# Kernel tuning notes

Hardware: AMD Instinct MI355X
Metric: run time of the kernel (lower is better)

Reference implementation:

```python
"""Hybrid chunk-causal streaming encoder trunk: DEPTH interleaved residual layers.

Layer i uses token mixer (i mod 2): 0 = Mamba-2 SSD mixer, 1 = differential attention.
Every layer is followed by a gated ConvFFN channel mixer. All sub-layers are pre-RMSNorm residual.

Inputs:
  x         (BATCH, SEQ, D_MODEL) float32  residual stream
  positions (BATCH, SEQ) int32             absolute frame positions (stream offset + index)
  plus per-layer parameters (see setup_inputs)
Output:
  (BATCH, SEQ, D_MODEL) float32
"""
import math
import jax, jax.numpy as jnp
from jax import lax

D_MODEL = 1024
BATCH = 8
SEQ = 2048
DEPTH = 4

CHUNK = 64
N_MIXERS = 2
N_SSD_LAYERS = (DEPTH + 1) // 2
N_ATTN_LAYERS = DEPTH // 2
EPS = 1e-6

SSD_EXPAND = 2
SSD_D_INNER = SSD_EXPAND * D_MODEL
SSD_HEAD_DIM = 64
SSD_HEADS = SSD_D_INNER // SSD_HEAD_DIM
SSD_GROUPS = 4
SSD_HEADS_PER_GROUP = SSD_HEADS // SSD_GROUPS
SSD_STATE = 128
SSD_CONV = 4
SSD_CONV_CH = SSD_D_INNER + 2 * SSD_GROUPS * SSD_STATE
SSD_IN = SSD_D_INNER + SSD_CONV_CH + SSD_HEADS

ATTN_HEADS = 8
ATTN_HEAD_DIM = D_MODEL // ATTN_HEADS // 2
ATTN_V_DIM = 2 * ATTN_HEAD_DIM
ATTN_IN = 3 * D_MODEL
ROPE_THETA = 500000.0
ROPE_DIM = ATTN_HEAD_DIM // 4
Q_BLOCK = 128

D_FF = 2816
FFN_CONV = 3


def rmsnorm(x, g):
    xf = x.astype(jnp.float32)
    y = xf * lax.rsqrt(jnp.mean(xf * xf, axis=-1, keepdims=True) + EPS)
    return (y * g).astype(x.dtype)


def causal_dwconv(x, w, b):
    k_width = w.shape[0]
    s = x.shape[1]
    xp = jnp.pad(x, ((0, 0), (k_width - 1, 0), (0, 0)))
    y = b
    for k in range(k_width):
        y = y + w[k] * xp[:, k:k + s]
    return y


def rope_tables(positions):
    inv_freq = ROPE_THETA ** (-jnp.arange(0, ROPE_DIM, 2, dtype=jnp.float32) / ROPE_DIM)
    ang = positions.astype(jnp.float32)[..., None] * inv_freq
    return jnp.cos(ang), jnp.sin(ang)


def apply_partial_rope(t, cos, sin):
    half = ROPE_DIM // 2
    c = cos[:, :, None, None, :]
    s = sin[:, :, None, None, :]
    tf = t.astype(jnp.float32)
    x1, x2, rest = tf[..., :half], tf[..., half:ROPE_DIM], tf[..., ROPE_DIM:]
    out = jnp.concatenate([x1 * c - x2 * s, x2 * c + x1 * s, rest], axis=-1)
    return out.astype(t.dtype)


def ssd_mixer(xn, in_w, conv_w, conv_b, dt_bias, a_log, d_skip, norm_g, out_w):
    b, s, _ = xn.shape
    nc = s // CHUNK
    G, R, P, N = SSD_GROUPS, SSD_HEADS_PER_GROUP, SSD_HEAD_DIM, SSD_STATE
    proj = xn @ in_w
    z = proj[..., :SSD_D_INNER]
    xbc = proj[..., SSD_D_INNER:SSD_D_INNER + SSD_CONV_CH]
    dt = proj[..., SSD_D_INNER + SSD_CONV_CH:]
    xbc = jax.nn.silu(causal_dwconv(xbc, conv_w, conv_b))
    xs = xbc[..., :SSD_D_INNER].reshape(b, nc, CHUNK, G, R, P)
    Bm = xbc[..., SSD_D_INNER:SSD_D_INNER + G * N].reshape(b, nc, CHUNK, G, N)
    Cm = xbc[..., SSD_D_INNER + G * N:].reshape(b, nc, CHUNK, G, N)
    dt = jax.nn.softplus(dt + dt_bias).reshape(b, nc, CHUNK, G, R)
    a = -jnp.exp(a_log).reshape(G, R)
    dA = (dt * a).transpose(0, 3, 4, 1, 2)
    x_dt = xs * dt[..., None]
    a_cs = jnp.cumsum(dA, axis=-1)
    seg = a_cs[..., :, None] - a_cs[..., None, :]
    tril = jnp.tril(jnp.ones((CHUNK, CHUNK), dtype=bool))
    lmat = jnp.where(tril, jnp.exp(jnp.where(tril, seg, -jnp.inf)), 0.0)
    cb = jnp.einsum("bclgn,bcsgn->bgcls", Cm, Bm)
    y_diag = jnp.einsum("bgrcls,bcsgrp->bclgrp", cb[:, :, None] * lmat, x_dt)
    decay = jnp.exp(a_cs[..., -1:] - a_cs)
    states = jnp.einsum("bclgn,bgrcl,bclgrp->cbgrpn", Bm, decay, x_dt)
    chunk_decay = jnp.exp(a_cs[..., -1]).transpose(3, 0, 1, 2)

    def step(h, inp):
        st, dec = inp
        return dec[..., None, None] * h + st, h

    _, h_in = lax.scan(step, jnp.zeros_like(states[0]), (states, chunk_decay))
    y_off = jnp.einsum("bclgn,cbgrpn,bgrcl->bclgrp", Cm, h_in, jnp.exp(a_cs))
    y = y_diag + y_off + xs * d_skip.reshape(G, R)[:, :, None]
    y = y.reshape(b, s, SSD_D_INNER)
    yg = (y * jax.nn.silu(z)).reshape(b, s, G, SSD_D_INNER // G)
    yg = rmsnorm(yg, 1.0).reshape(b, s, SSD_D_INNER) * norm_g
    return yg.astype(xn.dtype) @ out_w


def diff_attention(xn, cos, sin, in_w, q_norm_g, k_norm_g, lq1, lk1, lq2, lk2,
                   subln_g, out_w, lambda_init):
    b, s, _ = xn.shape
    H, HD = ATTN_HEADS, ATTN_HEAD_DIM
    proj = xn @ in_w
    q = proj[..., :D_MODEL].reshape(b, s, H, 2, HD)
    k = proj[..., D_MODEL:2 * D_MODEL].reshape(b, s, H, 2, HD)
    v = proj[..., 2 * D_MODEL:].reshape(b, s, H, ATTN_V_DIM)
    q = apply_partial_rope(rmsnorm(q, q_norm_g), cos, sin)
    k = apply_partial_rope(rmsnorm(k, k_norm_g), cos, sin)
    lam = (jnp.exp(jnp.sum(lq1.astype(jnp.float32) * lk1.astype(jnp.float32)))
           - jnp.exp(jnp.sum(lq2.astype(jnp.float32) * lk2.astype(jnp.float32)))
           + lambda_init)
    scale = 1.0 / math.sqrt(HD)
    outs = []
    for blk in range(s // Q_BLOCK):
        q0, q1 = blk * Q_BLOCK, (blk + 1) * Q_BLOCK
        qb = q[:, q0:q1]
        kc = k[:, :q1]
        vc = v[:, :q1]
        sc = jnp.einsum("bqhcd,bkhcd->bhcqk", qb, kc).astype(jnp.float32) * scale
        q_chunk = (q0 + jnp.arange(Q_BLOCK)) // CHUNK
        k_chunk = jnp.arange(q1) // CHUNK
        allowed = k_chunk[None, :] <= q_chunk[:, None]
        sc = jnp.where(allowed, sc, -jnp.inf)
        p = jax.nn.softmax(sc, axis=-1)
        attn = p[:, :, 0] - lam * p[:, :, 1]
        outs.append(jnp.einsum("bhqk,bkhe->bqhe", attn.astype(v.dtype), vc))
    o = jnp.concatenate(outs, axis=1)
    o = rmsnorm(o, subln_g) * (1.0 - lambda_init)
    return o.reshape(b, s, H * ATTN_V_DIM).astype(xn.dtype) @ out_w


def conv_ffn(xn, up_w, conv_w, conv_b, down_w):
    h = causal_dwconv(xn @ up_w, conv_w, conv_b)
    g, u = h[..., :D_FF], h[..., D_FF:]
    return (jax.nn.silu(g) * u) @ down_w


def setup_inputs(seed: int = 0) -> dict:
    key = jax.random.key(seed)
    ks = jax.random.split(key, 32)
    f32 = jnp.float32

    def nrm(k, shape, std):
        return jax.random.normal(k, shape, f32) * std

    def gain(k, shape):
        return 1.0 + 0.05 * jax.random.normal(k, shape, f32)

    out_scale = 1.0 / math.sqrt(2 * DEPTH)
    x = jax.random.normal(ks[0], (BATCH, SEQ, D_MODEL), f32)
    start = jax.random.randint(ks[1], (BATCH,), 0, 64) * CHUNK
    positions = (start[:, None] + jnp.arange(SEQ)[None, :]).astype(jnp.int32)
    dt0 = jnp.exp(jax.random.uniform(ks[6], (N_SSD_LAYERS, SSD_HEADS), f32,
                                     math.log(0.001), math.log(0.1)))
    return {
        "x": x,
        "positions": positions,
        "norm_mix_g": gain(ks[2], (DEPTH, D_MODEL)),
        "norm_ffn_g": gain(ks[3], (DEPTH, D_MODEL)),
        "ssd_in_w": nrm(ks[4], (N_SSD_LAYERS, D_MODEL, SSD_IN), D_MODEL ** -0.5),
        "ssd_conv_w": nrm(ks[5], (N_SSD_LAYERS, SSD_CONV, SSD_CONV_CH), SSD_CONV ** -0.5),
        "ssd_conv_b": nrm(ks[7], (N_SSD_LAYERS, SSD_CONV_CH), 0.02),
        "ssd_dt_bias": dt0 + jnp.log(-jnp.expm1(-dt0)),
        "ssd_a_log": jnp.log(jax.random.uniform(ks[8], (N_SSD_LAYERS, SSD_HEADS), f32, 1.0, 16.0)),
        "ssd_d": gain(ks[9], (N_SSD_LAYERS, SSD_HEADS)),
        "ssd_norm_g": gain(ks[10], (N_SSD_LAYERS, SSD_D_INNER)),
        "ssd_out_w": nrm(ks[11], (N_SSD_LAYERS, SSD_D_INNER, D_MODEL), SSD_D_INNER ** -0.5 * out_scale),
        "attn_in_w": nrm(ks[12], (N_ATTN_LAYERS, D_MODEL, ATTN_IN), D_MODEL ** -0.5),
        "attn_q_norm_g": gain(ks[13], (N_ATTN_LAYERS, ATTN_HEAD_DIM)),
        "attn_k_norm_g": gain(ks[14], (N_ATTN_LAYERS, ATTN_HEAD_DIM)),
        "attn_lq1": nrm(ks[15], (N_ATTN_LAYERS, ATTN_HEAD_DIM), 0.1),
        "attn_lk1": nrm(ks[16], (N_ATTN_LAYERS, ATTN_HEAD_DIM), 0.1),
        "attn_lq2": nrm(ks[17], (N_ATTN_LAYERS, ATTN_HEAD_DIM), 0.1),
        "attn_lk2": nrm(ks[18], (N_ATTN_LAYERS, ATTN_HEAD_DIM), 0.1),
        "attn_subln_g": gain(ks[19], (N_ATTN_LAYERS, ATTN_V_DIM)),
        "attn_out_w": nrm(ks[20], (N_ATTN_LAYERS, D_MODEL, D_MODEL), D_MODEL ** -0.5 * out_scale),
        "ffn_up_w": nrm(ks[21], (DEPTH, D_MODEL, 2 * D_FF), D_MODEL ** -0.5),
        "ffn_conv_w": nrm(ks[22], (DEPTH, FFN_CONV, 2 * D_FF), FFN_CONV ** -0.5),
        "ffn_conv_b": nrm(ks[23], (DEPTH, 2 * D_FF), 0.02),
        "ffn_down_w": nrm(ks[24], (DEPTH, D_FF, D_MODEL), D_FF ** -0.5 * out_scale),
    }


def reference(x, positions, norm_mix_g, norm_ffn_g,
              ssd_in_w, ssd_conv_w, ssd_conv_b, ssd_dt_bias, ssd_a_log, ssd_d,
              ssd_norm_g, ssd_out_w,
              attn_in_w, attn_q_norm_g, attn_k_norm_g, attn_lq1, attn_lk1,
              attn_lq2, attn_lk2, attn_subln_g, attn_out_w,
              ffn_up_w, ffn_conv_w, ffn_conv_b, ffn_down_w):
    cos, sin = rope_tables(positions)
    for i in range(DEPTH):
        j = i // N_MIXERS
        h = rmsnorm(x, norm_mix_g[i])
        if i % N_MIXERS == 0:
            x = x + ssd_mixer(h, ssd_in_w[j], ssd_conv_w[j], ssd_conv_b[j],
                              ssd_dt_bias[j], ssd_a_log[j], ssd_d[j],
                              ssd_norm_g[j], ssd_out_w[j])
        else:
            lambda_init = 0.8 - 0.6 * math.exp(-0.3 * i)
            x = x + diff_attention(h, cos, sin, attn_in_w[j], attn_q_norm_g[j],
                                   attn_k_norm_g[j], attn_lq1[j], attn_lk1[j],
                                   attn_lq2[j], attn_lk2[j], attn_subln_g[j],
                                   attn_out_w[j], lambda_init)
        h = rmsnorm(x, norm_ffn_g[i])
        x = x + conv_ffn(h, ffn_up_w[i], ffn_conv_w[i], ffn_conv_b[i], ffn_down_w[i])
    return x
```

## Files before the change

kernel.hip:

```cpp
#include <hip/hip_runtime.h>
#include <stdint.h>
#include <math.h>
#include <cstdio>
__device__ __forceinline__ int hw_lane_() { unsigned m = ~0u; asm volatile("" : "+s"(m)); return (int)__builtin_amdgcn_mbcnt_hi(m, __builtin_amdgcn_mbcnt_lo(m, 0u)); }
#define HW_LANE() hw_lane_()
template <int CTRL> __device__ __forceinline__ float xl_dpp(float v) { return __builtin_bit_cast(float, __builtin_amdgcn_mov_dpp(__builtin_bit_cast(int, v), CTRL, 0xF, 0xF, true)); }
__device__ __forceinline__ float xl_swap16_sum(float v) { const auto r = __builtin_amdgcn_permlane16_swap(__builtin_bit_cast(unsigned, v), __builtin_bit_cast(unsigned, v), false, false); const unsigned r0 = r[0], r1 = r[1]; return __builtin_bit_cast(float, r0) + __builtin_bit_cast(float, r1); }
__device__ __forceinline__ float xl_swap32_sum(float v) { const auto r = __builtin_amdgcn_permlane32_swap(__builtin_bit_cast(unsigned, v), __builtin_bit_cast(unsigned, v), false, false); const unsigned r0 = r[0], r1 = r[1]; return __builtin_bit_cast(float, r0) + __builtin_bit_cast(float, r1); }
__device__ __forceinline__ float xl_swap16_max(float v) { const auto r = __builtin_amdgcn_permlane16_swap(__builtin_bit_cast(unsigned, v), __builtin_bit_cast(unsigned, v), false, false); const unsigned r0 = r[0], r1 = r[1]; return fmaxf(__builtin_bit_cast(float, r0), __builtin_bit_cast(float, r1)); }
__device__ __forceinline__ float xl_swap32_max(float v) { const auto r = __builtin_amdgcn_permlane32_swap(__builtin_bit_cast(unsigned, v), __builtin_bit_cast(unsigned, v), false, false); const unsigned r0 = r[0], r1 = r[1]; return fmaxf(__builtin_bit_cast(float, r0), __builtin_bit_cast(float, r1)); }
__device__ __forceinline__ float xl_xor16(float v, bool odd16) { const auto r = __builtin_amdgcn_permlane16_swap(__builtin_bit_cast(unsigned, v), __builtin_bit_cast(unsigned, v), false, false); const unsigned r0 = r[0], r1 = r[1]; return __builtin_bit_cast(float, odd16 ? r0 : r1); }
__device__ __forceinline__ float xl_sum4(float v) { v += xl_dpp<0xB1>(v); v += xl_dpp<0x4E>(v); return v; }
__device__ __forceinline__ float xl_sum8(float v) { v = xl_sum4(v); v += xl_dpp<0x141>(v); return v; }
__device__ __forceinline__ float xl_sum16(float v) { v = xl_sum8(v); v += xl_dpp<0x140>(v); return v; }
__device__ __forceinline__ float xl_sum64(float v) { v = xl_sum16(v); v = xl_swap16_sum(v); return xl_swap32_sum(v); }
__device__ __forceinline__ float xl_max64(float v) { v = fmaxf(v, xl_dpp<0xB1>(v)); v = fmaxf(v, xl_dpp<0x4E>(v)); v = fmaxf(v, xl_dpp<0x141>(v)); v = fmaxf(v, xl_dpp<0x140>(v)); v = xl_swap16_max(v); return xl_swap32_max(v); }
__device__ __forceinline__ float xl_scan64(float v) {
    v += xl_dpp<0x111>(v); v += xl_dpp<0x112>(v); v += xl_dpp<0x114>(v); v += xl_dpp<0x118>(v);
    v += __builtin_bit_cast(float, __builtin_amdgcn_update_dpp(0, __builtin_bit_cast(int, v), 0x142, 0xA, 0xF, false));
    v += __builtin_bit_cast(float, __builtin_amdgcn_update_dpp(0, __builtin_bit_cast(int, v), 0x143, 0xC, 0xF, false));
    return v;
}
#ifndef RES_F16
#define RES_F16 1
#endif
#ifndef PG8_SP2
#define PG8_SP2 1
#endif
namespace pg8 {
#define PG8_LAS __attribute__((address_space(3)))
typedef unsigned short bf16_t;
typedef short bf16x8 __attribute__((ext_vector_type(8)));
typedef float f32x4 __attribute__((ext_vector_type(4)));
typedef unsigned u32x4 __attribute__((ext_vector_type(4)));
typedef unsigned u32x2 __attribute__((ext_vector_type(2)));
constexpr int BM = 256, BK = 64, HALF = 128, HTB = HALF * BK * 2  , STAGE_BYTES = 8 * HTB, NXCD = 8, WGM = 8;

__host__ __device__ __forceinline__ int lds_byte(int r, int c) { const int st = (r >> 4) * 2 + (c >> 5), rr = r & 15, cc = c & 31, ob = rr * 64 + cc * 2; return st * 1024 + (ob ^ (((ob >> 9) & 1) << 5)); }
__host__ __device__ __forceinline__ void stage_rc(int b, int& R, int& C) { const int st = b / 1024, sb = b % 1024, swz = sb ^ (((sb >> 9) & 1) << 5); R = (st >> 1) * 16 + swz / 64; C = (st & 1) * 32 + (swz % 64) / 2; }
__host__ __device__ __forceinline__ int perm32(int rho) { const int n = rho >> 4, i = rho & 15; return 8 * (i >> 2) + 4 * n + (i & 3); }

typedef _Float16 f16x8 __attribute__((ext_vector_type(8)));
template <bool F16> __device__ __forceinline__ f32x4 mma16(bf16x8 a, bf16x8 b, f32x4 c) {
    if constexpr (F16) return __builtin_amdgcn_mfma_f32_16x16x32_f16(__builtin_bit_cast(f16x8, a), __builtin_bit_cast(f16x8, b), c, 0, 0, 0);
    else return __builtin_amdgcn_mfma_f32_16x16x32_bf16(a, b, c, 0, 0, 0);
}
struct Unit { int pm, pn; };
struct Gemm { const bf16_t* A; const bf16_t* Bt; int lda, K, a_stride, a_off; };

struct StaticOrder {
    int nM, nN, nwg, G, c;
    __host__ __device__ void init(int nM_, int nN_, int G_, int c_) { nM = nM_; nN = nN_; nwg = nM * nN; G = G_; c = c_; }
    __host__ __device__ bool next(int i, Unit& u) const {
        const long L = (long)i * G + c; if (L >= nwg) return false;
        int wgid = (int)L; { const int q = nwg / NXCD, r = nwg % NXCD, xcd = wgid % NXCD, off = wgid / NXCD; wgid = (xcd < r ? xcd * (q + 1) : r * (q + 1) + (xcd - r) * q) + off; }
        const int nig = WGM * nN, gid = wgid / nig, fm = gid * WGM, gsz = (nM - fm) < WGM ? (nM - fm) : WGM;
        u.pm = fm + ((wgid % nig) % gsz); u.pn = (wgid % nig) / gsz; return true;
    }
};

__device__ __forceinline__ unsigned cvt_pk_bf16(float lo, float hi) { unsigned r; asm volatile("v_cvt_pk_bf16_f32 %0, %1, %2" : "=v"(r) : "v"(lo), "v"(hi)); return r; }

template <class Epi, class Sched>
__device__ __forceinline__ void gemm_phase(PG8_LAS unsigned char* lds, PG8_LAS unsigned char* elds, const Gemm g, const Sched& S, const Epi& E, const int wave_s) {
    int tid = wave_s * 64 + HW_LANE(); asm volatile("" : "+v"(tid));
    const int wid = __builtin_amdgcn_readfirstlane(tid >> 6), lane = tid & 63, wr = wid >> 2, wc = wid & 3, fr = lane & 15, fq = lane >> 4;
    const int K = g.K, nt = K / BK, lda = g.lda;
    unsigned voffA[2], voffB[2]; int aoff, boff;
#define PG8_LANECONST() do { int t_ = wave_s * 64 + HW_LANE(); asm volatile("" : "+v"(t_)); const int fr_ = t_ & 15, fq_ = (t_ >> 4) & 3; \
        _Pragma("unroll") for (int i = 0; i < 2; ++i) { int R, C; stage_rc(t_ * 16 + i * 8192, R, C); const int Rb = Epi::PERM ? ((R & ~31) + perm32(R & 31)) : R; \
            const int Ra = Epi::ROWIL ? ((R & ~63) | ((R & 15) << 2) | ((R >> 4) & 3)) : R;     \
            voffA[i] = (unsigned)(Ra * lda + C) * 2u; voffB[i] = (unsigned)(Rb * K + C) * 2u; } \
        aoff = lds_byte(wr * 64 + fr_, fq_ * 8); boff = lds_byte(wc * 32 + fr_, fq_ * 8); } while (0)
    PG8_LANECONST();
    const size_t kstep = (size_t)(BK * 2);
    const size_t hstepA = (size_t)HALF * lda * 2, hstepB = (size_t)HALF * K * 2;
    const size_t tstepB = 2 * hstepB;
    const unsigned ldsw = (unsigned)wid * 1024u;
#define PG8_SA(b, h) (((b) * 2 + (h)) * HTB)
#define PG8_SB(b, h) ((4 + (b) * 2 + (h)) * HTB)
#define PG8_STAGE(bufoff, gbase, voff) do { _Pragma("unroll") for (int _i = 0; _i < 2; ++_i) \
        __builtin_amdgcn_global_load_lds((const unsigned*)((const char*)(gbase) + (voff)[_i]), (PG8_LAS unsigned*)(lds + (bufoff) + ldsw + _i * 8192), 16, 0, 0); } while (0)
#define PG8_LDA(dst, b, h) do { _Pragma("unroll") for (int m = 0; m < 4; ++m) _Pragma("unroll") for (int k = 0; k < 2; ++k) dst[m][k] = *(const PG8_LAS bf16x8*)(lds + PG8_SA(b, h) + aoff + m * 2048 + k * 1024); } while (0)
#define PG8_LDB(dst, b, h) do { _Pragma("unroll") for (int n = 0; n < 2; ++n) _Pragma("unroll") for (int k = 0; k < 2; ++k) dst[n][k] = *(const PG8_LAS bf16x8*)(lds + PG8_SB(b, h) + boff + n * 2048 + k * 1024); } while (0)
#define PG8_MMA(ai, bj, At, Bt) do { __builtin_amdgcn_s_setprio(1); _Pragma("unroll") for (int m = 0; m < 4; ++m) _Pragma("unroll") for (int n = 0; n < 2; ++n) _Pragma("unroll") for (int k = 0; k < 2; ++k) \
        acc[ai][bj][m][n] = mma16<Epi::AF16>(Bt[n][k], At[m][k], acc[ai][bj][m][n]); __builtin_amdgcn_s_setprio(0); } while (0)
#define PG8_WAIT_V(n) asm volatile("s_waitcnt vmcnt(" #n ")" ::: "memory")
#define PG8_WAIT_L(n) asm volatile("s_waitcnt lgkmcnt(" #n ")" ::: "memory")
#define PG8_BAR __builtin_amdgcn_s_barrier()
#define PG8_SCHED __builtin_amdgcn_sched_barrier(0)
    Unit cur, nxt; int ui = 0;
    if (!S.next(0, cur)) return;
    if constexpr (Epi::KGROUP) E.unit_begin(cur, elds, wave_s);
    if constexpr (Epi::PREFETCH) E.prefetch(cur, elds, wave_s);
    float zf = 0.f; if constexpr (!Epi::KGROUP) asm volatile("" : "+v"(zf));
    f32x4 acc[2][2][4][2];
#pragma unroll
    for (int a = 0; a < 2; ++a)
#pragma unroll
        for (int b = 0; b < 2; ++b)
#pragma unroll
            for (int m = 0; m < 4; ++m)
#pragma unroll
                for (int n = 0; n < 2; ++n) acc[a][b][m][n] = (f32x4){zf, zf, zf, zf};
    bf16x8 At[4][2], B0[2][2], B1[2][2];
    const char* cA = (const char*)g.A + ((long)cur.pm * g.a_stride + g.a_off) * (long)lda * 2; const char* cB = (const char*)g.Bt + (size_t)cur.pn * tstepB;
#if PG8_SP2
    PG8_STAGE(PG8_SB(0, 0), cB, voffB); PG8_STAGE(PG8_SB(0, 1), cB + hstepB, voffB); PG8_STAGE(PG8_SA(0, 0), cA, voffA); PG8_STAGE(PG8_SA(0, 1), cA + hstepA, voffA);
    if (wr == 1) PG8_BAR;
    PG8_WAIT_V(2); PG8_BAR;
    PG8_STAGE(PG8_SB(1, 0), cB + kstep, voffB); PG8_STAGE(PG8_SA(1, 0), cA + kstep, voffA); PG8_STAGE(PG8_SB(1, 1), cB + hstepB + kstep, voffB);
    PG8_WAIT_V(6); PG8_BAR;
#else
    PG8_STAGE(PG8_SB(0, 0), cB, voffB); PG8_STAGE(PG8_SA(0, 0), cA, voffA); PG8_STAGE(PG8_SB(0, 1), cB + hstepB, voffB); PG8_STAGE(PG8_SA(0, 1), cA + hstepA, voffA);
    if (wr == 1) PG8_BAR;
    PG8_WAIT_V(4); PG8_BAR;
    PG8_STAGE(PG8_SB(1, 0), cB + kstep, voffB); PG8_STAGE(PG8_SA(1, 0), cA + kstep, voffA); PG8_STAGE(PG8_SB(1, 1), cB + hstepB + kstep, voffB);
    PG8_WAIT_V(6); PG8_BAR;
#endif
    for (;;) {
        const bool has_next = S.next(ui + 1, nxt);
        const char* nA = has_next ? (const char*)g.A + ((long)nxt.pm * g.a_stride + g.a_off) * (long)lda * 2 : cA; const char* nB = has_next ? (const char*)g.Bt + (size_t)nxt.pn * tstepB : cB;
        for (int t = 0; t < nt; t += 2) {
            const bool last = (t == nt - 2);
            const char* a1 = cA + (size_t)(t + 1) * kstep;
            const char* a2 = last ? nA : cA + (size_t)(t + 2) * kstep; const char* b2 = last ? nB : cB + (size_t)(t + 2) * kstep;
            const char* a3 = a2 + kstep; const char* b3 = b2 + kstep;
            if constexpr (Epi::KGROUP) { if (t > 0 && (t & 7) == 0) E.kgroup(acc, t >> 3, wr, elds); }
#if PG8_SP2
            PG8_LDB(B0, 0, 0); PG8_LDB(B1, 0, 1); PG8_SCHED; PG8_LDA(At, 0, 0); PG8_STAGE(PG8_SA(1, 1), a1 + hstepA, voffA);
            PG8_WAIT_V(8); PG8_WAIT_L(0); PG8_BAR; PG8_MMA(0, 0, At, B0); PG8_MMA(0, 1, At, B1); PG8_BAR; PG8_SCHED;
            PG8_LDA(At, 0, 1); PG8_STAGE(PG8_SB(0, 0), b2, voffB); PG8_STAGE(PG8_SB(0, 1), b2 + hstepB, voffB); PG8_STAGE(PG8_SA(0, 0), a2, voffA);
            PG8_WAIT_V(8); PG8_WAIT_L(0); PG8_BAR; PG8_MMA(1, 0, At, B0); PG8_MMA(1, 1, At, B1); PG8_BAR; PG8_SCHED;
            PG8_LDB(B0, 1, 0); PG8_LDB(B1, 1, 1); PG8_SCHED; PG8_LDA(At, 1, 0); PG8_STAGE(PG8_SA(0, 1), a2 + hstepA, voffA);
            PG8_WAIT_V(8); PG8_WAIT_L(0); PG8_BAR; PG8_MMA(0, 0, At, B0); PG8_MMA(0, 1, At, B1); PG8_BAR; PG8_SCHED;
            PG8_LDA(At, 1, 1); PG8_STAGE(PG8_SB(1, 0), b3, voffB); PG8_STAGE(PG8_SB(1, 1), b3 + hstepB, voffB); PG8_STAGE(PG8_SA(1, 0), a3, voffA);
            PG8_WAIT_V(8); PG8_WAIT_L(0); PG8_BAR; PG8_MMA(1, 0, At, B0); PG8_MMA(1, 1, At, B1); PG8_BAR; PG8_SCHED;
#else
            PG8_LDB(B0, 0, 0); PG8_SCHED; PG8_LDA(At, 0, 0); PG8_STAGE(PG8_SA(1, 1), a1 + hstepA, voffA);
            PG8_WAIT_L(8); PG8_BAR; PG8_WAIT_L(0); PG8_MMA(0, 0, At, B0); PG8_BAR; PG8_SCHED;
            PG8_LDB(B1, 0, 1); PG8_STAGE(PG8_SB(0, 0), b2, voffB);
            PG8_BAR; PG8_WAIT_L(0); PG8_MMA(0, 1, At, B1); PG8_BAR;
            PG8_LDA(At, 0, 1); PG8_STAGE(PG8_SA(0, 0), a2, voffA);
            PG8_BAR; PG8_WAIT_L(0); PG8_MMA(1, 0, At, B0); PG8_BAR; PG8_SCHED;
            PG8_STAGE(PG8_SB(0, 1), b2 + hstepB, voffB);
            PG8_WAIT_V(6); PG8_BAR; PG8_MMA(1, 1, At, B1); PG8_BAR;
            PG8_LDB(B0, 1, 0); PG8_SCHED; PG8_LDA(At, 1, 0); PG8_STAGE(PG8_SA(0, 1), a2 + hstepA, voffA);
            PG8_WAIT_L(8); PG8_BAR; PG8_WAIT_L(0); PG8_MMA(0, 0, At, B0); PG8_BAR; PG8_SCHED;
            PG8_LDB(B1, 1, 1); PG8_STAGE(PG8_SB(1, 0), b3, voffB);
            PG8_BAR; PG8_WAIT_L(0); PG8_MMA(0, 1, At, B1); PG8_BAR;
            PG8_LDA(At, 1, 1); PG8_STAGE(PG8_SA(1, 0), a3, voffA);
            PG8_BAR; PG8_WAIT_L(0); PG8_MMA(1, 0, At, B0); PG8_BAR; PG8_SCHED;
            PG8_STAGE(PG8_SB(1, 1), b3 + hstepB, voffB);
            PG8_WAIT_V(6); PG8_BAR; PG8_MMA(1, 1, At, B1); PG8_BAR;
#endif
        }
        if (wr == 0) { if constexpr (Epi::PREFETCH) PG8_WAIT_V(8);
            PG8_BAR; }
        E(acc, cur, wr, wc, elds);
        if (!has_next) break;
        if constexpr (Epi::PREFETCH) E.prefetch(nxt, elds, wave_s);
#pragma unroll
        for (int a = 0; a < 2; ++a)
#pragma unroll
            for (int b = 0; b < 2; ++b)
#pragma unroll
                for (int m = 0; m < 4; ++m)
#pragma unroll
                    for (int n = 0; n < 2; ++n) acc[a][b][m][n] = (f32x4){zf, zf, zf, zf};
        cur = nxt; cA = nA; cB = nB; ++ui;
        if constexpr (Epi::KGROUP) E.unit_begin(cur, elds, wave_s);
        PG8_LANECONST();
        if (wr == 1) PG8_BAR;
    }
    PG8_WAIT_V(0);
    PG8_BAR;
#undef PG8_LANECONST
#undef PG8_SA
#undef PG8_SB
#undef PG8_STAGE
#undef PG8_LDA
#undef PG8_LDB
#undef PG8_MMA
}
}
namespace epi {
using pg8::f32x4; using pg8::u32x4; using pg8::u32x2; using pg8::bf16_t; using pg8::Unit; using pg8::cvt_pk_bf16;
constexpr int MROWS = 16384, DMODEL = 1024;
constexpr float EPS = 1e-6f;
#define EPI_LAS __attribute__((address_space(3)))

__device__ __forceinline__ float row_rstd(const float* ssq, int row) {
    const f32x4 a = *(const f32x4*)(ssq + (size_t)row * 4);
    const float s = (a[0] + a[1]) + (a[2] + a[3]);
    return __builtin_amdgcn_rsqf(s * (1.0f / DMODEL) + EPS);
}
template <int MSTEP> __device__ __forceinline__ void rstd8(const float* ssq, int row0, bool clamp, float (&rs)[2][4]) {
    f32x4 p[2][4];
#pragma unroll
    for (int ai = 0; ai < 2; ++ai)
#pragma unroll
        for (int m = 0; m < 4; ++m) { int row = row0 + ai * 128 + m * MSTEP; if (clamp) row = row < 0 ? 0 : (row >= MROWS ? MROWS - 1 : row); p[ai][m] = *(const f32x4*)(ssq + (size_t)row * 4); }
#pragma unroll
    for (int ai = 0; ai < 2; ++ai)
#pragma unroll
        for (int m = 0; m < 4; ++m) { const f32x4 a = p[ai][m]; rs[ai][m] = __builtin_amdgcn_rsqf(((a[0] + a[1]) + (a[2] + a[3])) * (1.0f / DMODEL) + EPS); }
}
template <int CTRL> __device__ __forceinline__ float dppf(float old, float src) {
    return __builtin_bit_cast(float, __builtin_amdgcn_update_dpp(__builtin_bit_cast(int, old), __builtin_bit_cast(int, src), CTRL, 0xF, 0xF, false));
}
template <int CTRL> __device__ __forceinline__ float dppa(float src) {
    return __builtin_bit_cast(float, __builtin_amdgcn_mov_dpp(__builtin_bit_cast(int, src), CTRL, 0xF, 0xF, true));
}
__device__ __forceinline__ f32x4 silu4(f32x4 v) {
    const f32x4 t = v * (-1.4426950408889634f); f32x4 e;
#pragma unroll
    for (int i = 0; i < 4; ++i) e[i] = __builtin_amdgcn_exp2f(t[i]);
    e = e + 1.0f;
#pragma unroll
    for (int i = 0; i < 4; ++i) e[i] = __builtin_amdgcn_rcpf(e[i]);
    return v * e;
}
template <int CTRL> __device__ __forceinline__ float dppz(float src) {
    return __builtin_bit_cast(float, __builtin_amdgcn_update_dpp(0, __builtin_bit_cast(int, src), CTRL, 0xF, 0xF, true));
}
__device__ __forceinline__ float softplus_fast(float v) {
    const float t = __builtin_amdgcn_exp2f(-1.4426950408889634f * fabsf(v));
    const float l = (t < 0.015625f) ? t * (1.0f - t * (0.5f - t * 0.33333334f)) : 0.6931471805599453f * __builtin_amdgcn_logf(1.0f + t);
    return fmaxf(v, 0.f) + l;
}
__device__ __forceinline__ float silu_fast(float v) { return v * __builtin_amdgcn_rcpf(1.0f + __builtin_amdgcn_exp2f(-1.4426950408889634f * v)); }

#ifndef RES_LO
#define RES_LO (RES_F16 ? 0 : 1)
#endif
typedef _Float16 h2_t __attribute__((ext_vector_type(2)));
__device__ __forceinline__ unsigned pk_f16(float lo, float hi) { const h2_t v = {(_Float16)lo, (_Float16)hi}; return __builtin_bit_cast(unsigned, v); }
__device__ __forceinline__ float f16_lo(unsigned w) { const h2_t v = __builtin_bit_cast(h2_t, w); const _Float16 a = v[0]; return (float)a; }
__device__ __forceinline__ float f16_hi(unsigned w) { const h2_t v = __builtin_bit_cast(h2_t, w); const _Float16 a = v[1]; return (float)a; }
template <int MODE  > struct EpiResidual {
    static constexpr bool PERM = true, ROWIL = false, KGROUP = false, PREFETCH = false, AF16 = false;
    const float* xin_f32; float* xout_f32; bf16_t* xh; bf16_t* xl; float* ssq; int dry;
    __device__ __forceinline__ void operator()(f32x4 (&acc)[2][2][4][2], const Unit& u, int wr, int wc, EPI_LAS unsigned char* elds) const {
        int fr, fq; { int t_ = HW_LANE(); asm volatile("" : "+v"(t_)); fr = t_ & 15; fq = (t_ >> 4) & 3; }
        EPI_LAS float* P = (EPI_LAS float*)elds;
        const int col0 = u.pn * 256 + wc * 32 + 8 * fq;
#pragma unroll
        for (int ai = 0; ai < 2; ++ai) {
            u32x4 xa[4][2], xb_[4][2];
#pragma unroll
            for (int m = 0; m < 4; ++m)
#pragma unroll
                for (int bj = 0; bj < 2; ++bj) {
                    const size_t o = (size_t)(u.pm * 256 + ai * 128 + wr * 64 + m * 16 + fr) * DMODEL + col0 + bj * 128;
                    if (MODE == 1) { xa[m][bj] = *(const u32x4*)(xin_f32 + o); xb_[m][bj] = *(const u32x4*)(xin_f32 + o + 4); }
                    else { xa[m][bj] = *(const u32x4*)(xh + o); xb_[m][bj] = RES_LO ? *(const u32x4*)(xl + o) : (u32x4){0u, 0u, 0u, 0u}; }
                }
#pragma unroll
            for (int m = 0; m < 4; ++m) {
                const int row = u.pm * 256 + ai * 128 + wr * 64 + m * 16 + fr;
                float s = 0.f;
#pragma unroll
                for (int bj = 0; bj < 2; ++bj) {
                    const size_t o = (size_t)row * DMODEL + col0 + bj * 128;
                    f32x4 v0, v1;
                    if (MODE == 1) { v0 = __builtin_bit_cast(f32x4, xa[m][bj]); v1 = __builtin_bit_cast(f32x4, xb_[m][bj]); }
                    else {
#pragma unroll
                        for (int i = 0; i < 2; ++i) {
                            if (RES_F16) { v0[2 * i] = f16_lo(xa[m][bj][i]); v0[2 * i + 1] = f16_hi(xa[m][bj][i]); v1[2 * i] = f16_lo(xa[m][bj][2 + i]); v1[2 * i + 1] = f16_hi(xa[m][bj][2 + i]); continue; }
                            v0[2 * i] = __builtin_bit_cast(float, xa[m][bj][i] << 16) + __builtin_bit_cast(float, xb_[m][bj][i] << 16);
                            v0[2 * i + 1] = __builtin_bit_cast(float, xa[m][bj][i] & 0xffff0000u) + __builtin_bit_cast(float, xb_[m][bj][i] & 0xffff0000u);
                            v1[2 * i] = __builtin_bit_cast(float, xa[m][bj][2 + i] << 16) + __builtin_bit_cast(float, xb_[m][bj][2 + i] << 16);
                            v1[2 * i + 1] = __builtin_bit_cast(float, xa[m][bj][2 + i] & 0xffff0000u) + __builtin_bit_cast(float, xb_[m][bj][2 + i] & 0xffff0000u);
                        }
                    }
                    v0 = v0 + acc[ai][bj][m][0]; v1 = v1 + acc[ai][bj][m][1];
                    s += ((v0[0] * v0[0] + v0[1] * v0[1]) + (v0[2] * v0[2] + v0[3] * v0[3])) + ((v1[0] * v1[0] + v1[1] * v1[1]) + (v1[2] * v1[2] + v1[3] * v1[3]));
                    if (MODE == 2) { if (!dry) { *(f32x4*)(xout_f32 + o) = v0; *(f32x4*)(xout_f32 + o + 4) = v1; } }
                    else {
                        u32x4 h; h.x = cvt_pk_bf16(v0[0], v0[1]); h.y = cvt_pk_bf16(v0[2], v0[3]); h.z = cvt_pk_bf16(v1[0], v1[1]); h.w = cvt_pk_bf16(v1[2], v1[3]);
                        if (RES_F16) { h.x = pk_f16(v0[0], v0[1]); h.y = pk_f16(v0[2], v0[3]); h.z = pk_f16(v1[0], v1[1]); h.w = pk_f16(v1[2], v1[3]); }
                        u32x4 l;
                        l.x = cvt_pk_bf16(v0[0] - __builtin_bit_cast(float, h.x << 16), v0[1] - __builtin_bit_cast(float, h.x & 0xffff0000u));
                        l.y = cvt_pk_bf16(v0[2] - __builtin_bit_cast(float, h.y << 16), v0[3] - __builtin_bit_cast(float, h.y & 0xffff0000u));
                        l.z = cvt_pk_bf16(v1[0] - __builtin_bit_cast(float, h.z << 16), v1[1] - __builtin_bit_cast(float, h.z & 0xffff0000u));
                        l.w = cvt_pk_bf16(v1[2] - __builtin_bit_cast(float, h.w << 16), v1[3] - __builtin_bit_cast(float, h.w & 0xffff0000u));
                        if (!dry) { *(u32x4*)(xh + o) = h; if (RES_LO) *(u32x4*)(xl + o) = l; }
                    }
                }
                s = xl_swap32_sum(xl_swap16_sum(s));
                if (fq == 0) P[(ai * 128 + wr * 64 + m * 16 + fr) * 4 + wc] = s;
            }
            asm volatile("" ::: "memory");
        }
        asm volatile("s_waitcnt lgkmcnt(0)" ::: "memory"); __builtin_amdgcn_s_barrier(); asm volatile("" ::: "memory");
        { const int t = (wr * 4 + wc) * 64 + fq * 16 + fr; if (t < 256) { const f32x4 p = *(const EPI_LAS f32x4*)(P + t * 4); ssq[(size_t)(u.pm * 256 + t) * 4 + u.pn] = (p[0] + p[1]) + (p[2] + p[3]); } }
        asm volatile("s_waitcnt lgkmcnt(0)" ::: "memory"); __builtin_amdgcn_s_barrier(); asm volatile("" ::: "memory");
    }
};

template <int MODE> struct EpiResidualG {
    static constexpr bool PERM = true, ROWIL = false, KGROUP = true, PREFETCH = false, AF16 = false;
    const float* xin_f32; bf16_t* xh; bf16_t* xl; float* ssq; const float* ssqp; int dry;
    __device__ __forceinline__ void unit_begin(const Unit& u, EPI_LAS unsigned char* elds, int wave_s) const {
        int t = wave_s * 64 + HW_LANE(); asm volatile("" : "+v"(t));
        if (t < 256) {
            const f32x4* p = (const f32x4*)(ssqp + (size_t)(u.pm * 256 + t) * 32);
            float r[4];
#pragma unroll
            for (int g = 0; g < 4; ++g) { const f32x4 a = p[2 * g], b = p[2 * g + 1]; r[g] = __builtin_amdgcn_rsqf((((a[0] + a[1]) + (a[2] + a[3])) + ((b[0] + b[1]) + (b[2] + b[3]))) * (1.0f / 512.0f) + EPS); }
            *(EPI_LAS f32x4*)(elds + 4096 + t * 16) = (f32x4){r[0] / r[1], r[1] / r[2], r[2] / r[3], r[3]};
        }
    }
    __device__ __forceinline__ void kgroup(f32x4 (&acc)[2][2][4][2], int g, int wr, EPI_LAS unsigned char* elds) const {
        int fr; { int t_ = HW_LANE(); asm volatile("" : "+v"(t_)); fr = t_ & 15; }
        const EPI_LAS float* RG = (const EPI_LAS float*)(elds + 4096) + (g - 1);
#pragma unroll
        for (int ai = 0; ai < 2; ++ai)
#pragma unroll
            for (int m = 0; m < 4; ++m) {
                const float f = RG[(ai * 128 + wr * 64 + m * 16 + fr) * 4];
#pragma unroll
                for (int bj = 0; bj < 2; ++bj) { acc[ai][bj][m][0] *= f; acc[ai][bj][m][1] *= f; }
            }
    }
    __device__ __forceinline__ void operator()(f32x4 (&acc)[2][2][4][2], const Unit& u, int wr, int wc, EPI_LAS unsigned char* elds) const {
        kgroup(acc, 4, wr, elds);
        const EpiResidual<MODE> R{xin_f32, nullptr, xh, xl, ssq, dry};
        R(acc, u, wr, wc, elds);
    }
};

struct EpiSsdIn {
    static constexpr bool PERM = true, ROWIL = false, KGROUP = false, PREFETCH = false, AF16 = (RES_F16 != 0);
    bf16_t* proj; float* dt; const float* dtbias; const float* ssq;
    __device__ __forceinline__ void operator()(f32x4 (&acc)[2][2][4][2], const Unit& u, int wr, int wc, EPI_LAS unsigned char*) const {
        int fr, fq; { int t_ = HW_LANE(); asm volatile("" : "+v"(t_)); fr = t_ & 15; fq = (t_ >> 4) & 3; }
        float rsv[2][4]; rstd8<16>(ssq, u.pm * 256 + wr * 64 + fr, false, rsv);
#pragma unroll
        for (int ai = 0; ai < 2; ++ai)
#pragma unroll
            for (int m = 0; m < 4; ++m) {
                const int row = u.pm * 256 + ai * 128 + wr * 64 + m * 16 + fr;
                const float rs = rsv[ai][m];
                if (u.pn < 20) {
#pragma unroll
                    for (int bj = 0; bj < 2; ++bj) {
                        const f32x4 v0 = acc[ai][bj][m][0] * rs, v1 = acc[ai][bj][m][1] * rs;
                        u32x4 w; w.x = cvt_pk_bf16(v0[0], v0[1]); w.y = cvt_pk_bf16(v0[2], v0[3]); w.z = cvt_pk_bf16(v1[0], v1[1]); w.w = cvt_pk_bf16(v1[2], v1[3]);
                        *(u32x4*)(proj + (size_t)row * 5120 + u.pn * 256 + bj * 128 + wc * 32 + 8 * fq) = w;
                    }
                } else if (wc == 0) {
#pragma unroll
                    for (int n = 0; n < 2; ++n) {
                        const int c = 8 * fq + 4 * n;
                        const f32x4 b = *(const f32x4*)(dtbias + c);
                        f32x4 v = acc[ai][0][m][n] * rs + b, o;
#pragma unroll
                        for (int e = 0; e < 4; ++e) o[e] = softplus_fast(v[e]);
                        *(f32x4*)(dt + (size_t)row * 32 + c) = o;
                    }
                }
            }
    }
};

struct EpiQKV {
    static constexpr bool PERM = true, ROWIL = false, KGROUP = false, PREFETCH = false, AF16 = (RES_F16 != 0);
    bf16_t* proj; const float* ssq; const float* qg; const float* kg; const float* rope;
    __device__ __forceinline__ void operator()(f32x4 (&acc)[2][2][4][2], const Unit& u, int wr, int wc, EPI_LAS unsigned char* elds) const {
        int fr, fq; { int t_ = HW_LANE(); asm volatile("" : "+v"(t_)); fr = t_ & 15; fq = (t_ >> 4) & 3; }
        EPI_LAS float* P = (EPI_LAS float*)elds;
        EPI_LAS f32x4* RT = (EPI_LAS f32x4*)(elds + 8192);
        const bool isqk = u.pn < 8;
        f32x4 rp_[2];
        const int t_id = (wr * 4 + wc) * 64 + fq * 16 + fr;
        if (isqk) {
#pragma unroll
            for (int i = 0; i < 2; ++i) rp_[i] = *(const f32x4*)(rope + (size_t)u.pm * 256 * 16 + (size_t)(t_id * 2 + i) * 4);
        }
        float rsv[2][4]; rstd8<16>(ssq, u.pm * 256 + wr * 64 + fr, false, rsv);
#pragma unroll
        for (int ai = 0; ai < 2; ++ai)
#pragma unroll
            for (int m = 0; m < 4; ++m) {
                const int trow = ai * 128 + wr * 64 + m * 16 + fr;
                const float rs = rsv[ai][m];
#pragma unroll
                for (int bj = 0; bj < 2; ++bj) {
                    acc[ai][bj][m][0] *= rs; acc[ai][bj][m][1] *= rs;
                    if (isqk) {
                        const f32x4 a = acc[ai][bj][m][0], b = acc[ai][bj][m][1];
                        float s = ((a[0] * a[0] + a[1] * a[1]) + (a[2] * a[2] + a[3] * a[3])) + ((b[0] * b[0] + b[1] * b[1]) + (b[2] * b[2] + b[3] * b[3]));
                        s = xl_swap32_sum(xl_swap16_sum(s));
                        if (fq == 0) P[trow * 8 + bj * 4 + wc] = s;
                    }
                }
            }
        if (isqk) { RT[t_id * 2] = rp_[0]; RT[t_id * 2 + 1] = rp_[1]; }
        if (isqk) {
            asm volatile("s_waitcnt lgkmcnt(0)" ::: "memory"); __builtin_amdgcn_s_barrier(); asm volatile("" ::: "memory");
            const float* g = (u.pn < 4) ? qg : kg;
            const int d0 = 32 * (wc & 1) + 8 * fq;
            const f32x4 g0 = *(const f32x4*)(g + d0), g1 = *(const f32x4*)(g + d0 + 4);
            const float qs = (u.pn < 4) ? (1.4426950408889634f * 0.125f) : 1.0f;
            const bool dorope = (wc & 1) == 0;
#pragma unroll
            for (int ai = 0; ai < 2; ++ai)
#pragma unroll
                for (int m = 0; m < 4; ++m) {
                    const int trow = ai * 128 + wr * 64 + m * 16 + fr;
                    const int row = u.pm * 256 + trow;
                    f32x4 c0 = {1.f, 1.f, 1.f, 1.f}, c1 = c0, s0 = {0.f, 0.f, 0.f, 0.f}, s1 = s0;
                    if (dorope && fq < 2) {
                        c0 = RT[trow * 4 + 0]; c1 = RT[trow * 4 + 1]; s0 = RT[trow * 4 + 2]; s1 = RT[trow * 4 + 3];
                        if (fq == 0) { s0 = -s0; s1 = -s1; }
                    }
#pragma unroll
                    for (int bj = 0; bj < 2; ++bj) {
                        const float tot = P[trow * 8 + bj * 4 + wc] + P[trow * 8 + bj * 4 + (wc ^ 1)];
                        const float nr = qs * __builtin_amdgcn_rsqf(tot * (1.0f / 64.0f) + EPS);
                        f32x4 v0 = acc[ai][bj][m][0] * g0 * nr, v1 = acc[ai][bj][m][1] * g1 * nr;
                        if (dorope) {
                            f32x4 o0, o1;
#pragma unroll
                            for (int e = 0; e < 4; ++e) { o0[e] = xl_xor16(v0[e], (fq & 1) != 0); o1[e] = xl_xor16(v1[e], (fq & 1) != 0); }
                            v0 = v0 * c0 + o0 * s0; v1 = v1 * c1 + o1 * s1;
                        }
                        u32x4 w; w.x = cvt_pk_bf16(v0[0], v0[1]); w.y = cvt_pk_bf16(v0[2], v0[3]); w.z = cvt_pk_bf16(v1[0], v1[1]); w.w = cvt_pk_bf16(v1[2], v1[3]);
                        *(u32x4*)(proj + (size_t)row * 3072 + u.pn * 256 + bj * 128 + wc * 32 + 8 * fq) = w;
                    }
                    asm volatile("" ::: "memory");
                }
            asm volatile("s_waitcnt lgkmcnt(0)" ::: "memory"); __builtin_amdgcn_s_barrier(); asm volatile("" ::: "memory");
        } else {
#pragma unroll
            for (int ai = 0; ai < 2; ++ai)
#pragma unroll
                for (int m = 0; m < 4; ++m) {
                    const int row = u.pm * 256 + ai * 128 + wr * 64 + m * 16 + fr;
#pragma unroll
                    for (int bj = 0; bj < 2; ++bj) {
                        const f32x4 v0 = acc[ai][bj][m][0], v1 = acc[ai][bj][m][1];
                        u32x4 w; w.x = cvt_pk_bf16(v0[0], v0[1]); w.y = cvt_pk_bf16(v0[2], v0[3]); w.z = cvt_pk_bf16(v1[0], v1[1]); w.w = cvt_pk_bf16(v1[2], v1[3]);
                        *(u32x4*)(proj + (size_t)row * 3072 + u.pn * 256 + bj * 128 + wc * 32 + 8 * fq) = w;
                    }
                }
        }
    }
};

struct EpiSsdConv {
    static constexpr bool PERM = true, ROWIL = true, KGROUP = false, PREFETCH = true, AF16 = (RES_F16 != 0);
    bf16_t* zp; bf16_t* xbc; float* dt; const float* ssq; const float* cp; int dry;
    template <bool MASK>
    __device__ __forceinline__ void conv_body(f32x4 (&acc)[2][2][4][2], const Unit& u, int wr, int wc, int fr, int fq, const EPI_LAS f32x4* hb, int R0) const {
        bf16_t* const obase = (u.pn < 8) ? zp + u.pn * 256 : xbc + (u.pn - 8) * 256;
        const int old_ = (u.pn < 8) ? 2048 : 3072;
#pragma unroll
        for (int bj = 0; bj < 2; ++bj) {
            u32x2 keep[2][4];
#pragma unroll
            for (int n = 0; n < 2; ++n) {
                const int tc = bj * 128 + wc * 32 + 8 * fq + 4 * n;
                const EPI_LAS float* pt = (const EPI_LAS float*)((const EPI_LAS unsigned char*)hb + 12288) + tc;
                const f32x4 bb = *(const EPI_LAS f32x4*)pt, w0 = *(const EPI_LAS f32x4*)(pt + 256), w1 = *(const EPI_LAS f32x4*)(pt + 512), w2 = *(const EPI_LAS f32x4*)(pt + 768), w3 = *(const EPI_LAS f32x4*)(pt + 1024);
#pragma unroll
                for (int ai = 0; ai < 2; ++ai) {
                    f32x4 h1 = {0.f, 0.f, 0.f, 0.f}, h2 = h1, h3 = h1;
                    const int pwr = wr ^ 1, pai = (wr == 1) ? ai : ai - 1;
                    if (pai >= 0 && fr == 0) { const int idx = (((pwr * 2 + pai) * 4 + wc) * 3 * 4 + fq) * 4 + bj * 2 + n;
                        h1 = hb[idx]; h2 = hb[idx + 16]; h3 = hb[idx + 32]; }
                    const f32x4 v0 = acc[ai][bj][0][n], v1 = acc[ai][bj][1][n], v2 = acc[ai][bj][2][n], v3 = acc[ai][bj][3][n];
                    f32x4 p1, p2, p3;
#pragma unroll
                    for (int e = 0; e < 4; ++e) { p1[e] = dppf<0x111>(h1[e], v1[e]); p2[e] = dppf<0x111>(h2[e], v2[e]); p3[e] = dppf<0x111>(h3[e], v3[e]); }
#pragma unroll
                    for (int m = 0; m < 4; ++m) {
                        const int trow = ai * 128 + wr * 64 + 4 * fr + m, row = R0 + trow;
                        const f32x4 cv = (m == 0) ? v0 : (m == 1) ? v1 : (m == 2) ? v2 : v3;
                        f32x4 x1 = (m == 0) ? p3 : (m == 1) ? v0 : (m == 2) ? v1 : v2;
                        f32x4 x2 = (m == 0) ? p2 : (m == 1) ? p3 : (m == 2) ? v0 : v1;
                        f32x4 x3 = (m == 0) ? p1 : (m == 1) ? p2 : (m == 2) ? p3 : v0;
                        if (MASK) { const int ts = row & 2047; const f32x4 z4 = {0.f, 0.f, 0.f, 0.f}; if (ts < 1) x1 = z4; if (ts < 2) x2 = z4; if (ts < 3) x3 = z4; }
                        const bool valid = trow >= 3 && row < MROWS;
                        const f32x4 o = silu4(bb + w0 * x3 + w1 * x2 + w2 * x1 + w3 * cv);
                        if (n == 0) { keep[ai][m].x = cvt_pk_bf16(o[0], o[1]); keep[ai][m].y = cvt_pk_bf16(o[2], o[3]); }
                        else if (valid) {
                            u32x4 w; w.x = keep[ai][m].x; w.y = keep[ai][m].y; w.z = cvt_pk_bf16(o[0], o[1]); w.w = cvt_pk_bf16(o[2], o[3]);
                            *(u32x4*)(obase + (size_t)row * old_ + tc - 4) = w;
                        }
                    }
                    asm volatile("" ::: "memory");
                }
            }
        }
    }
    __device__ __forceinline__ void prefetch(const Unit& u, EPI_LAS unsigned char* elds, int wave_s) const {
        if (wave_s < 5) {
            int l_ = HW_LANE(); asm volatile("" : "+v"(l_)); const int t_id = wave_s * 64 + l_;
            __builtin_amdgcn_global_load_lds((const unsigned*)(cp + (size_t)wave_s * 5376 + u.pn * 256 + l_ * 4), (EPI_LAS unsigned*)(elds + 12288 + wave_s * 1024), 16, 0, 0);
            if (wave_s < 4) {
                int row = u.pm * 253 - 3 + t_id; row = row < 0 ? 0 : (row >= MROWS ? MROWS - 1 : row);
                __builtin_amdgcn_global_load_lds((const unsigned*)(ssq + (size_t)row * 4), (EPI_LAS unsigned*)(elds + 17408 + wave_s * 1024), 16, 0, 0);
            }
        }
    }
    __device__ __forceinline__ void operator()(f32x4 (&acc)[2][2][4][2], const Unit& u, int wr, int wc, EPI_LAS unsigned char* elds) const {
#ifdef PROBE_EPI_MODE
        if (dry == 3) { asm volatile("" :: "v"(acc[0][0][0][0][0]), "v"(acc[1][1][3][1][3])); return; }
#endif
        int fr, fq; { int t_ = HW_LANE(); asm volatile("" : "+v"(t_)); fr = t_ & 15; fq = (t_ >> 4) & 3; }
        const int R0 = u.pm * 253 - 3;
        EPI_LAS f32x4* hb = (EPI_LAS f32x4*)elds;
        { float rsv[2][4];
          const EPI_LAS f32x4* SS = (const EPI_LAS f32x4*)(elds + 17408) + wr * 64 + 4 * fr;
#pragma unroll
          for (int ai = 0; ai < 2; ++ai)
#pragma unroll
            for (int m = 0; m < 4; ++m) { const f32x4 a = SS[ai * 128 + m]; rsv[ai][m] = __builtin_amdgcn_rsqf(((a[0] + a[1]) + (a[2] + a[3])) * (1.0f / DMODEL) + EPS); }
#pragma unroll
          for (int ai = 0; ai < 2; ++ai)
#pragma unroll
            for (int m = 0; m < 4; ++m)
#pragma unroll
                for (int bj = 0; bj < 2; ++bj) { acc[ai][bj][m][0] *= rsv[ai][m]; acc[ai][bj][m][1] *= rsv[ai][m]; } }
        if (u.pn == 20) {
            if (wc == 0) {
#pragma unroll
                for (int ai = 0; ai < 2; ++ai)
#pragma unroll
                    for (int m = 0; m < 4; ++m) {
                        const int trow = ai * 128 + wr * 64 + 4 * fr + m, row = R0 + trow;
                        if (trow >= 3 && row < MROWS) {
#pragma unroll
                            for (int n = 0; n < 2; ++n) {
                                const int c = 8 * fq + 4 * n;
                                const f32x4 b = *(const EPI_LAS f32x4*)(elds + 12288 + c * 4);
                                f32x4 v = acc[ai][0][m][n] + b, o;
#pragma unroll
                                for (int e = 0; e < 4; ++e) o[e] = softplus_fast(v[e]);
                                *(f32x4*)(dt + (size_t)row * 32 + c) = o;
                            }
                        }
                    }
            }
            asm volatile("s_waitcnt lgkmcnt(0)" ::: "memory"); __builtin_amdgcn_s_barrier(); asm volatile("" ::: "memory");
            return;
        }
        if (fr == 15) {
#pragma unroll
            for (int ai = 0; ai < 2; ++ai)
#pragma unroll
                for (int m = 1; m < 4; ++m) {
                    const int idx = ((((wr * 2 + ai) * 4 + wc) * 3 + (m - 1)) * 4 + fq) * 4;
                    hb[idx + 0] = acc[ai][0][m][0]; hb[idx + 1] = acc[ai][0][m][1]; hb[idx + 2] = acc[ai][1][m][0]; hb[idx + 3] = acc[ai][1][m][1];
                }
        }
        asm volatile("s_waitcnt lgkmcnt(0)" ::: "memory"); __builtin_amdgcn_s_barrier(); asm volatile("" ::: "memory");
        const int tf = (u.pm * 253) & 2047;
        if (dry < 2) { if (tf <= 2 || tf + 252 >= 2048) conv_body<true>(acc, u, wr, wc, fr, fq, hb, R0); else conv_body<false>(acc, u, wr, wc, fr, fq, hb, R0); }
        asm volatile("s_waitcnt lgkmcnt(0)" ::: "memory"); __builtin_amdgcn_s_barrier(); asm volatile("" ::: "memory");
    }
};

struct EpiConvGate {
    static constexpr bool PERM = true, ROWIL = true, KGROUP = false, PREFETCH = true, AF16 = (RES_F16 != 0);
    bf16_t* H; const float* ssq; const float* cw; const float* cb; int dry;
    template <bool MASK>
    __device__ __forceinline__ void body(f32x4 (&acc)[2][2][4][2], const Unit& u, int wr, int wc, int fr, int fq, const EPI_LAS f32x4* hb, int R0) const {
        constexpr int DFF = 2816;
        u32x2 keep[2][4];
#pragma unroll
        for (int n = 0; n < 2; ++n) {
            const int ch = u.pn * 128 + wc * 32 + 8 * fq + 4 * n;
            const EPI_LAS float* pt = (const EPI_LAS float*)((const EPI_LAS unsigned char*)hb + 8192) + wc * 32 + 8 * fq + 4 * n;
            const f32x4 bg = *(const EPI_LAS f32x4*)pt, bu = *(const EPI_LAS f32x4*)(pt + 128);
            const f32x4 w0g = *(const EPI_LAS f32x4*)(pt + 256), w0u = *(const EPI_LAS f32x4*)(pt + 384), w1g = *(const EPI_LAS f32x4*)(pt + 512), w1u = *(const EPI_LAS f32x4*)(pt + 640), w2g = *(const EPI_LAS f32x4*)(pt + 768), w2u = *(const EPI_LAS f32x4*)(pt + 896);
#pragma unroll
            for (int ai = 0; ai < 2; ++ai) {
                f32x4 hg2 = {0.f, 0.f, 0.f, 0.f}, hg3 = hg2, hu2 = hg2, hu3 = hg2;
                const int pwr = wr ^ 1, pai = (wr == 1) ? ai : ai - 1;
                if (pai >= 0 && fr == 0) { const int idx = (((pwr * 2 + pai) * 4 + wc) * 2 * 4 + fq) * 4;
                    hg2 = hb[idx + n]; hu2 = hb[idx + 2 + n]; hg3 = hb[idx + 16 + n]; hu3 = hb[idx + 16 + 2 + n]; }
                const f32x4 g0 = acc[ai][0][0][n], g1_ = acc[ai][0][1][n], g2_ = acc[ai][0][2][n], g3_ = acc[ai][0][3][n];
                const f32x4 u0 = acc[ai][1][0][n], u1_ = acc[ai][1][1][n], u2_ = acc[ai][1][2][n], u3_ = acc[ai][1][3][n];
                f32x4 pg2, pg3, pu2, pu3;
#pragma unroll
                for (int e = 0; e < 4; ++e) { pg2[e] = dppf<0x111>(hg2[e], g2_[e]); pg3[e] = dppf<0x111>(hg3[e], g3_[e]); pu2[e] = dppf<0x111>(hu2[e], u2_[e]); pu3[e] = dppf<0x111>(hu3[e], u3_[e]); }
#pragma unroll
                for (int m = 0; m < 4; ++m) {
                    const int trow = ai * 128 + wr * 64 + 4 * fr + m, row = R0 + trow;
                    const f32x4 cg = (m == 0) ? g0 : (m == 1) ? g1_ : (m == 2) ? g2_ : g3_, cu = (m == 0) ? u0 : (m == 1) ? u1_ : (m == 2) ? u2_ : u3_;
                    f32x4 xg1 = (m == 0) ? pg3 : (m == 1) ? g0 : (m == 2) ? g1_ : g2_, xg2 = (m == 0) ? pg2 : (m == 1) ? pg3 : (m == 2) ? g0 : g1_;
                    f32x4 xu1 = (m == 0) ? pu3 : (m == 1) ? u0 : (m == 2) ? u1_ : u2_, xu2 = (m == 0) ? pu2 : (m == 1) ? pu3 : (m == 2) ? u0 : u1_;
                    if (MASK) { const int ts = row & 2047; const f32x4 z4 = {0.f, 0.f, 0.f, 0.f}; if (ts < 1) { xg1 = z4; xu1 = z4; } if (ts < 2) { xg2 = z4; xu2 = z4; } }
                    const f32x4 gv = bg + w0g * xg2 + w1g * xg1 + w2g * cg;
                    const f32x4 uv = bu + w0u * xu2 + w1u * xu1 + w2u * cu;
                    const f32x4 o = silu4(gv) * uv;
                    if (n == 0) { keep[ai][m].x = cvt_pk_bf16(o[0], o[1]); keep[ai][m].y = cvt_pk_bf16(o[2], o[3]); }
                    else if (trow >= 2 && row < MROWS) {
                        u32x4 w; w.x = keep[ai][m].x; w.y = keep[ai][m].y; w.z = cvt_pk_bf16(o[0], o[1]); w.w = cvt_pk_bf16(o[2], o[3]);
                        asm volatile("" :: "v"(w.x), "v"(w.y), "v"(w.z), "v"(w.w));
                        if (!dry) *(u32x4*)(H + (size_t)row * DFF + ch - 4) = w;
                    }
                }
                asm volatile("" ::: "memory");
            }
        }
    }
    __device__ __forceinline__ void prefetch(const Unit& u, EPI_LAS unsigned char* elds, int wave_s) const {
        if (wave_s < 4) {
            int l_ = HW_LANE(); asm volatile("" : "+v"(l_)); const int t_id = wave_s * 64 + l_;
            const int k = t_id >> 5, c = u.pn * 128 + (t_id & 31) * 4;
            __builtin_amdgcn_global_load_lds((const unsigned*)((k < 2 ? cb + k * 2816 : cw + (size_t)(k - 2) * 2816) + c), (EPI_LAS unsigned*)(elds + 8192 + wave_s * 1024), 16, 0, 0);
            int row = u.pm * 254 - 2 + t_id; row = row < 0 ? 0 : (row >= MROWS ? MROWS - 1 : row);
            __builtin_amdgcn_global_load_lds((const unsigned*)(ssq + (size_t)row * 4), (EPI_LAS unsigned*)(elds + 12288 + wave_s * 1024), 16, 0, 0);
        }
    }
    __device__ __forceinline__ void operator()(f32x4 (&acc)[2][2][4][2], const Unit& u, int wr, int wc, EPI_LAS unsigned char* elds) const {
#ifdef PROBE_EPI_MODE
        if (dry == 3) { asm volatile("" :: "v"(acc[0][0][0][0][0]), "v"(acc[1][1][3][1][3])); return; }
#endif
        int fr, fq; { int t_ = HW_LANE(); asm volatile("" : "+v"(t_)); fr = t_ & 15; fq = (t_ >> 4) & 3; }
        const int R0 = u.pm * 254 - 2;
        EPI_LAS f32x4* hb = (EPI_LAS f32x4*)elds;
        const int t_id = (wr * 4 + wc) * 64 + fq * 16 + fr;
        (void)t_id;
        { float rsv[2][4];
          const EPI_LAS f32x4* SS = (const EPI_LAS f32x4*)(elds + 12288) + wr * 64 + 4 * fr;
#pragma unroll
          for (int ai = 0; ai < 2; ++ai)
#pragma unroll
            for (int m = 0; m < 4; ++m) { const f32x4 a = SS[ai * 128 + m]; rsv[ai][m] = __builtin_amdgcn_rsqf(((a[0] + a[1]) + (a[2] + a[3])) * (1.0f / DMODEL) + EPS); }
#pragma unroll
          for (int ai = 0; ai < 2; ++ai)
#pragma unroll
            for (int m = 0; m < 4; ++m)
#pragma unroll
                for (int bj = 0; bj < 2; ++bj) { acc[ai][bj][m][0] *= rsv[ai][m]; acc[ai][bj][m][1] *= rsv[ai][m]; } }
        if (fr == 15) {
#pragma unroll
            for (int ai = 0; ai < 2; ++ai)
#pragma unroll
                for (int m = 2; m < 4; ++m) {
                    const int idx = ((((wr * 2 + ai) * 4 + wc) * 2 + (m - 2)) * 4 + fq) * 4;
                    hb[idx + 0] = acc[ai][0][m][0]; hb[idx + 1] = acc[ai][0][m][1]; hb[idx + 2] = acc[ai][1][m][0]; hb[idx + 3] = acc[ai][1][m][1];
                }
        }
        asm volatile("s_waitcnt lgkmcnt(0)" ::: "memory"); __builtin_amdgcn_s_barrier(); asm volatile("" ::: "memory");
        const int tf = (u.pm * 254) & 2047;
        if (dry < 2 || dry > 4) { if (tf <= 1 || tf + 253 >= 2048) body<true>(acc, u, wr, wc, fr, fq, hb, R0); else body<false>(acc, u, wr, wc, fr, fq, hb, R0); }
        asm volatile("s_waitcnt lgkmcnt(0)" ::: "memory"); __builtin_amdgcn_s_barrier(); asm volatile("" ::: "memory");
    }
};
}
namespace attn {
using pg8::bf16_t; using pg8::bf16x8; using pg8::f32x4; using pg8::u32x4;
typedef float f32x16 __attribute__((ext_vector_type(16)));
typedef short s16x4 __attribute__((ext_vector_type(4)));
#define AT_LAS __attribute__((address_space(3)))
constexpr int LD = 3072, SEQ = 2048;
constexpr int KT_BYTES = 16384, VT_BYTES = 16384, STG = KT_BYTES + VT_BYTES;
constexpr int L_X = 0;
constexpr int L_WSF = 2 * STG;
constexpr int L_OST = L_WSF + 8 * 256;
constexpr int LDS_BYTES = L_OST + 4 * 8192;
__device__ __forceinline__ int crow(int r, int hi) { return (r & 3) + 8 * (r >> 2) + 4 * hi; }
__device__ __forceinline__ unsigned cvtpk(float lo, float hi) { typedef float f2 __attribute__((ext_vector_type(2))); typedef __bf16 b2 __attribute__((ext_vector_type(2))); f2 v = {lo, hi}; b2 b = __builtin_convertvector(v, b2); return __builtin_bit_cast(unsigned, b); }
__device__ __forceinline__ s16x4 vtr(const AT_LAS char* p) { typedef short v4 __attribute__((ext_vector_type(4))); return __builtin_bit_cast(s16x4, __builtin_amdgcn_ds_read_tr16_b64_v4i16((AT_LAS v4*)p)); }

struct Params { bf16_t* qkv; float mb; float lam; int dry; };

template <int MODE = 0>
__device__ __forceinline__ void unit(const Params& P, int b, int h, int blk, AT_LAS char* lds, const int wave_s) {
    int tid = wave_s * 64 + HW_LANE(); asm volatile("" : "+v"(tid));
    const int lane = tid & 63, r32 = lane & 31, hi = lane >> 5;
    const int wid = __builtin_amdgcn_readfirstlane(tid >> 6), comp = wid >> 2, w4 = wid & 3;
    const size_t rowb = (size_t)b * SEQ;
    const int q0 = blk * 128;
    const int nt = 2 * blk + 2, my_nt = 2 * blk + (w4 >> 1) + 1;
    const bf16_t* Kg = P.qkv + rowb * LD + 1024 + h * 128;
    const bf16_t* Vg = P.qkv + rowb * LD + 2048 + h * 128;
    u32x4 kreg[2], vreg[2];
    int kdst[2], vdst[2];
#pragma unroll
    for (int i = 0; i < 2; ++i) {
        const int p = tid + 512 * i, key = p >> 4, c16 = p & 15;
        kdst[i] = key * 256 + ((c16 ^ (key & 15)) << 4);
        vdst[i] = KT_BYTES + (c16 >> 2) * 4096 + (key >> 4) * 1024 + ((key >> 3) & 1) * 512 + (key & 7) * 64 + (c16 & 3) * 16;
    }
#define AT_LOAD(t) do { _Pragma("unroll") for (int i = 0; i < 2; ++i) { const int p = tid + 512 * i, key = p >> 4, c16 = p & 15; const size_t go = (size_t)((t) * 64 + key) * LD + c16 * 8; \
        kreg[i] = *(const u32x4*)(Kg + go); vreg[i] = *(const u32x4*)(Vg + go); } } while (0)
#define AT_STORE(s) do { _Pragma("unroll") for (int i = 0; i < 2; ++i) { *(AT_LAS u32x4*)(lds + (s) * STG + kdst[i]) = kreg[i]; *(AT_LAS u32x4*)(lds + (s) * STG + vdst[i]) = vreg[i]; } } while (0)
    AT_LOAD(0);
    bf16x8 qr[4];
    {
        const bf16_t* Qw = P.qkv + (rowb + q0 + w4 * 32 + r32) * LD + h * 128 + comp * 64 + hi * 8;
#pragma unroll
        for (int d0 = 0; d0 < 4; ++d0) qr[d0] = *(const bf16x8*)(Qw + d0 * 16);
    }
    AT_STORE(0);
    __syncthreads();
    f32x16 o[4];
#pragma unroll
    for (int i = 0; i < 4; ++i)
#pragma unroll
        for (int r = 0; r < 16; ++r) o[i][r] = 0.f;
    float lsum = 0.f;
    f32x16 negm;
#pragma unroll
    for (int r = 0; r < 16; ++r) negm[r] = -P.mb;
    const int kbase = r32 * 256, ksw = r32 & 15;
    const int vbase = KT_BYTES + ((lane >> 4) & 1) * 32 + (lane & 3) * 8 + (4 * hi + ((lane & 15) >> 2)) * 64;
    for (int t = 0; t < nt; ++t) {
        const int s = t & 1;
        if (MODE != 4) { if (t + 1 < nt) AT_LOAD(t + 1); }
        if (t < my_nt) {
            const AT_LAS char* st = lds + s * STG;
            bf16x8 kf[8];
#pragma unroll
            for (int d0 = 0; d0 < 4; ++d0) {
                const int ch = comp * 8 + 2 * d0 + hi;
                kf[2 * d0] = *(const AT_LAS bf16x8*)(st + kbase + ((ch ^ ksw) << 4));
                kf[2 * d0 + 1] = *(const AT_LAS bf16x8*)(st + kbase + 32 * 256 + ((ch ^ ksw) << 4));
            }
            s16x4 vlo[2][4], vhi[2][4];
#define AT_VLOAD(bk, buf) do { _Pragma("unroll") for (int ks = 0; ks < 4; ++ks) { vlo[buf][ks] = vtr(st + vbase + (bk) * 4096 + ks * 1024); vhi[buf][ks] = vtr(st + vbase + (bk) * 4096 + ks * 1024 + 512); } } while (0)
            AT_VLOAD(0, 0);
            __builtin_amdgcn_sched_barrier(0);
            f32x16 p0 = negm, p1 = negm;
            if (MODE != 3) {
#pragma unroll
            for (int d0 = 0; d0 < 4; ++d0) {
                p0 = __builtin_amdgcn_mfma_f32_32x32x16_bf16(kf[2 * d0], qr[d0], p0, 0, 0, 0);
                p1 = __builtin_amdgcn_mfma_f32_32x32x16_bf16(kf[2 * d0 + 1], qr[d0], p1, 0, 0, 0);
            } }
            __builtin_amdgcn_sched_barrier(0);
            AT_VLOAD(1, 1);
            __builtin_amdgcn_sched_barrier(0);
            float sacc0 = 0.f, sacc1 = 0.f;
#pragma unroll
            for (int r = 0; r < 16; ++r) { if (MODE != 1) { p0[r] = __builtin_amdgcn_exp2f(p0[r]); p1[r] = __builtin_amdgcn_exp2f(p1[r]); } sacc0 += p0[r]; sacc1 += p1[r]; }
            lsum += sacc0 + sacc1;
            u32x4 pw[4];
#pragma unroll
            for (int j = 0; j < 4; ++j) { pw[0][j] = cvtpk(p0[2 * j], p0[2 * j + 1]); pw[1][j] = cvtpk(p0[8 + 2 * j], p0[8 + 2 * j + 1]); pw[2][j] = cvtpk(p1[2 * j], p1[2 * j + 1]); pw[3][j] = cvtpk(p1[8 + 2 * j], p1[8 + 2 * j + 1]); }
#define AT_PV(bk, buf) do { _Pragma("unroll") for (int ks = 0; ks < 4; ++ks) { \
                const bf16x8 vf = {vlo[buf][ks][0], vlo[buf][ks][1], vlo[buf][ks][2], vlo[buf][ks][3], vhi[buf][ks][0], vhi[buf][ks][1], vhi[buf][ks][2], vhi[buf][ks][3]}; \
                if (MODE != 2) o[bk] = __builtin_amdgcn_mfma_f32_32x32x16_bf16(__builtin_bit_cast(bf16x8, pw[ks]), vf, o[bk], 0, 0, 0); else asm volatile("" :: "v"(pw[ks])); } } while (0)
            __builtin_amdgcn_sched_barrier(0);
            AT_PV(0, 0); __builtin_amdgcn_sched_barrier(0); AT_VLOAD(2, 0); __builtin_amdgcn_sched_barrier(0);
            AT_PV(1, 1); __builtin_amdgcn_sched_barrier(0); AT_VLOAD(3, 1); __builtin_amdgcn_sched_barrier(0);
            AT_PV(2, 0);
            AT_PV(3, 1);
#undef AT_VLOAD
#undef AT_PV
        }
        if (MODE != 4) { if (t + 1 < nt) AT_STORE(s ^ 1); }
        if (MODE != 5) __syncthreads();
    }
    lsum = xl_swap32_sum(lsum);
    AT_LAS float* wsf = (AT_LAS float*)(lds + L_WSF) + wid * 64;
    if (hi == 0) wsf[r32] = lsum;
    asm volatile("s_waitcnt lgkmcnt(0)" ::: "memory");
    float rl[16];
    const float sc = comp ? P.lam : 1.0f;
#pragma unroll
    for (int r = 0; r < 16; ++r) rl[r] = sc * __builtin_amdgcn_rcpf(wsf[crow(r, hi)]);
    AT_LAS float* X = (AT_LAS float*)(lds + L_X) + w4 * 4096 + lane;
    if (comp == 1) {
#pragma unroll
        for (int bk = 0; bk < 4; ++bk)
#pragma unroll
            for (int r = 0; r < 16; ++r) X[(bk * 16 + r) * 64] = o[bk][r] * rl[r];
    }
    __syncthreads();
    if (comp == 0) {
        float ss[16];
#pragma unroll
        for (int r = 0; r < 16; ++r) ss[r] = 0.f;
#pragma unroll
        for (int bk = 0; bk < 4; ++bk)
#pragma unroll
            for (int r = 0; r < 16; ++r) { const float v = o[bk][r] * rl[r] - X[(bk * 16 + r) * 64]; o[bk][r] = v; ss[r] += v * v; }
#pragma unroll
        for (int r = 0; r < 16; ++r) {
            float s = ss[r];
            s = xl_swap16_sum(xl_sum16(s));
            ss[r] = __builtin_amdgcn_rsqf(s * (1.0f / 128.0f) + 1e-6f);
        }
        AT_LAS bf16_t* stg = (AT_LAS bf16_t*)(lds + L_OST) + w4 * 4096;
#pragma unroll
        for (int bk = 0; bk < 4; ++bk)
#pragma unroll
            for (int r = 0; r < 16; ++r) { const float v = o[bk][r] * ss[r]; stg[crow(r, hi) * 128 + bk * 32 + r32] = (bf16_t)(cvtpk(v, 0.f) & 0xffffu); }
        asm volatile("s_waitcnt lgkmcnt(0)" ::: "memory");
        bf16_t* Ow = P.qkv + (rowb + q0 + w4 * 32) * LD + h * 128;
#pragma unroll
        for (int i = 0; i < 8; ++i) { const int row = i * 4 + (lane >> 4), c = lane & 15; const u32x4 v = *(const AT_LAS u32x4*)(stg + row * 128 + c * 8); if (!P.dry) *(u32x4*)(Ow + (size_t)row * LD + c * 8) = v; }
    }
    __syncthreads();
#undef AT_LOAD
#undef AT_STORE
}
}
namespace scan {
using pg8::bf16_t; using pg8::bf16x8; using pg8::f32x4; using pg8::u32x4; using pg8::u32x2;
typedef float f32x16 __attribute__((ext_vector_type(16)));
#define SC_LAS __attribute__((address_space(3)))
#define SC_BAR() do { asm volatile("s_waitcnt lgkmcnt(0)" ::: "memory"); __builtin_amdgcn_s_barrier(); asm volatile("" ::: "memory"); } while (0)
constexpr int SEQ = 2048, CH = 64;
constexpr int L_C = 0;
constexpr int L_B = 16384;
constexpr int L_XD = 32768;
constexpr int L_XW = 40960;
constexpr int L_G = 49152;
constexpr int L_H = 57344;
constexpr int L_Y = 73728;
constexpr int L_S = L_Y + 64 * 68 * 4;
constexpr int LDS_BYTES = L_S + 32 * 1024;
__device__ __forceinline__ unsigned cvtpk(float lo, float hi) { typedef float f2 __attribute__((ext_vector_type(2))); typedef __bf16 b2 __attribute__((ext_vector_type(2))); f2 v = {lo, hi}; b2 b = __builtin_convertvector(v, b2); return __builtin_bit_cast(unsigned, b); }
typedef short s16x4 __attribute__((ext_vector_type(4)));
__device__ __forceinline__ s16x4 vtr(const SC_LAS char* p) { typedef short v4 __attribute__((ext_vector_type(4))); return __builtin_bit_cast(s16x4, __builtin_amdgcn_ds_read_tr16_b64_v4i16((SC_LAS v4*)p)); }
__device__ __forceinline__ float lo16(unsigned w) { return __builtin_bit_cast(float, w << 16); }
__device__ __forceinline__ float hi16(unsigned w) { return __builtin_bit_cast(float, w & 0xffff0000u); }
__device__ __forceinline__ int img_off(int l) { return (l >> 4) * 1024 + ((l >> 3) & 1) * 512 + (l & 7) * 64; }

struct Params { const bf16_t* xbc; bf16_t* zp; const float* dt; const float* a_log; const float* dskip; float* ssqp; int dry; };

__device__ __forceinline__ void unit(const Params& P, int b, int h, SC_LAS char* lds, const int wave_s) {
    int tid = wave_s * 64 + HW_LANE(); asm volatile("" : "+v"(tid));
    const int wid = __builtin_amdgcn_readfirstlane(tid >> 6);
    const int g = h >> 3;
    const size_t rowb = (size_t)b * SEQ;
    const float a_h = -expf(P.a_log[h]), dsk = P.dskip[h];
    unsigned zu = 0u; asm volatile("" : "+v"(zu));
    {
        const int lane_ = tid & 63;
#pragma unroll
        for (int q = 0; q < 4; ++q) {
            const int cc = wid * 4 + q;
            const float dtv = P.dt[(rowb + cc * 64 + lane_) * 32 + h];
            float acs = dtv * a_h;
            acs = xl_scan64(acs);
            const float last = __builtin_bit_cast(float, __builtin_amdgcn_readlane(__builtin_bit_cast(int, acs), 63));
            SC_LAS float* sc = (SC_LAS float*)(lds + L_S) + cc * 256;
            sc[lane_] = dtv; sc[64 + lane_] = acs; sc[128 + lane_] = __expf(last - acs); sc[192 + lane_] = __expf(acs);
        }
    }
    for (int i = tid; i < 16384 / 16; i += 512) *(SC_LAS u32x4*)(lds + L_H + i * 16) = (u32x4){zu, zu, zu, zu};
    f32x16 hacc0, hacc1;
#pragma unroll
    for (int r = 0; r < 16; ++r) { hacc0[r] = 0.f; hacc1[r] = 0.f; }
    const int tid0 = tid;
    u32x4 xr, zr, br[2], cr[2];
#define SC_LOAD(t0_, XR, ZR) do { const int t_ = tid0; const size_t r1 = rowb + (t0_) + (t_ >> 3); \
        XR = *(const u32x4*)(P.xbc + r1 * 3072 + h * 64 + (t_ & 7) * 8); ZR = *(const u32x4*)(P.zp + r1 * 2048 + h * 64 + (t_ & 7) * 8); \
        _Pragma("unroll") for (int i = 0; i < 2; ++i) { const int p_ = t_ + 512 * i; const size_t r2 = rowb + (t0_) + (p_ >> 4); \
            br[i] = *(const u32x4*)(P.xbc + r2 * 3072 + 2048 + g * 128 + (p_ & 15) * 8); cr[i] = *(const u32x4*)(P.xbc + r2 * 3072 + 2560 + g * 128 + (p_ & 15) * 8); } } while (0)
    SC_LOAD(0, xr, zr);
    __syncthreads();
    for (int c = 0; c < SEQ / CH; ++c) {
        const int t0 = c * CH;
        int tid = tid0; asm volatile("" : "+v"(tid));
        const int lane = tid & 63, r32 = lane & 31, hi = lane >> 5, fr = lane & 15, fq = lane >> 4;
        const int orow = tid >> 3, ocg = tid & 7;
        SC_LAS float* s_dt = (SC_LAS float*)(lds + L_S) + c * 256; SC_LAS float* s_acs = s_dt + 64; SC_LAS float* s_dec = s_dt + 128; SC_LAS float* s_ea = s_dt + 192;
        {
            const float d = s_dt[orow], dd = d * s_dec[orow];
            u32x4 w1, w2;
#pragma unroll
            for (int i = 0; i < 4; ++i) { const float a = lo16(xr[i]), bq = hi16(xr[i]); w1[i] = cvtpk(a * d, bq * d); w2[i] = cvtpk(a * dd, bq * dd); }
            const int off = (ocg >> 2) * 4096 + img_off(orow) + (ocg & 3) * 16;
            *(SC_LAS u32x4*)(lds + L_XD + off) = w1; *(SC_LAS u32x4*)(lds + L_XW + off) = w2;
#pragma unroll
            for (int i = 0; i < 2; ++i) { const int p = tid + 512 * i, l = p >> 4, c16 = p & 15;
                *(SC_LAS u32x4*)(lds + L_B + (c16 >> 2) * 4096 + img_off(l) + (c16 & 3) * 16) = br[i];
                *(SC_LAS u32x4*)(lds + L_C + l * 256 + ((c16 ^ (l & 15)) << 4)) = cr[i]; }
        }
        const u32x4 xcur = xr, zcur = zr;
        if (c + 1 < SEQ / CH) SC_LOAD(t0 + CH, xr, zr);
        SC_BAR();
        f32x16 yacc;
#pragma unroll
        for (int r = 0; r < 16; ++r) yacc[r] = 0.f;
        const int yli = (wid >> 1) & 1, ypi = wid & 1;
        if (wid < 3) {
            const int si = (wid == 2) ? 1 : 0, li = (wid == 0) ? 0 : 1;
            const int srow = 32 * si + r32, lrow = 32 * li + r32;
            f32x16 cb;
#pragma unroll
            for (int r = 0; r < 16; ++r) cb[r] = 0.f;
            bf16x8 fa[8], fb[8];
#pragma unroll
            for (int ks = 0; ks < 8; ++ks) {
                const int chk = 2 * ks + hi;
                fa[ks] = *(const SC_LAS bf16x8*)(lds + L_B + (chk >> 2) * 4096 + img_off(srow) + (chk & 3) * 16);
                fb[ks] = *(const SC_LAS bf16x8*)(lds + L_C + lrow * 256 + ((chk ^ (lrow & 15)) << 4));
            }
            __builtin_amdgcn_sched_barrier(0);
#pragma unroll
            for (int ks = 0; ks < 8; ++ks) cb = __builtin_amdgcn_mfma_f32_32x32x16_bf16(fa[ks], fb[ks], cb, 0, 0, 0);
            const float al = s_acs[lrow];
#pragma unroll
            for (int q4 = 0; q4 < 4; ++q4) {
                const int s0 = 32 * si + 8 * q4 + 4 * hi;
                float gv[4];
#pragma unroll
                for (int e = 0; e < 4; ++e) { const int sidx = s0 + e; gv[e] = (sidx <= lrow) ? cb[4 * q4 + e] * __expf(al - s_acs[sidx]) : 0.f; }
                u32x2 w; w.x = cvtpk(gv[0], gv[1]); w.y = cvtpk(gv[2], gv[3]);
                *(SC_LAS u32x2*)(lds + L_G + lrow * 128 + (((s0 >> 3) ^ (lrow & 7)) << 4) + (s0 & 7) * 2) = w;
            }
        } else if (wid >= 4) {
            const int lrow = 32 * yli + r32, prow = 32 * ypi + r32;
            bf16x8 fa[8], fb[8];
#pragma unroll
            for (int ks = 0; ks < 8; ++ks) {
                const int chk = 2 * ks + hi;
                fa[ks] = *(const SC_LAS bf16x8*)(lds + L_C + lrow * 256 + ((chk ^ (lrow & 15)) << 4));
                fb[ks] = *(const SC_LAS bf16x8*)(lds + L_H + prow * 256 + ((chk ^ (prow & 15)) << 4));
            }
            __builtin_amdgcn_sched_barrier(0);
#pragma unroll
            for (int ks = 0; ks < 8; ++ks) yacc = __builtin_amdgcn_mfma_f32_32x32x16_bf16(fa[ks], fb[ks], yacc, 0, 0, 0);
        }
        SC_BAR();
        if (wid >= 4) {
#pragma unroll
            for (int r = 0; r < 16; ++r) yacc[r] *= s_ea[32 * yli + (r & 3) + 8 * (r >> 2) + 4 * hi];
            const int lrow = 32 * yli + r32;
            const int tbn = ((lane >> 4) & 1) * 32 + (lane & 3) * 8 + hi * 512 + ((lane & 15) >> 2) * 64;
            bf16x8 ga[4]; s16x4 xb0[4], xb1[4];
#pragma unroll
            for (int ks = 0; ks < 4; ++ks) {
                const int chk = 2 * ks + hi;
                ga[ks] = *(const SC_LAS bf16x8*)(lds + L_G + lrow * 128 + ((chk ^ (lrow & 7)) << 4));
                xb0[ks] = vtr(lds + L_XD + ypi * 4096 + ks * 1024 + tbn); xb1[ks] = vtr(lds + L_XD + ypi * 4096 + ks * 1024 + tbn + 256);
            }
            __builtin_amdgcn_sched_barrier(0);
#pragma unroll
            for (int ks = 0; ks < 4; ++ks) {
                if (ks < 2 * (yli + 1)) {
                    const bf16x8 bb = {xb0[ks][0], xb0[ks][1], xb0[ks][2], xb0[ks][3], xb1[ks][0], xb1[ks][1], xb1[ks][2], xb1[ks][3]};
                    yacc = __builtin_amdgcn_mfma_f32_32x32x16_bf16(ga[ks], bb, yacc, 0, 0, 0);
                }
            }
#pragma unroll
            for (int r = 0; r < 16; ++r) ((SC_LAS float*)(lds + L_Y))[(32 * yli + (r & 3) + 8 * (r >> 2) + 4 * hi) * 68 + 32 * ypi + r32] = yacc[r];
        } else {
            const float cd = __expf(s_acs[63]);
#pragma unroll
            for (int r = 0; r < 16; ++r) { hacc0[r] *= cd; hacc1[r] *= cd; }
            const int tb = ((lane >> 4) & 1) * 32 + (lane & 3) * 8 + (4 * hi + ((lane & 15) >> 2)) * 64;
            s16x4 a0[4], a1[4], b0[4], b1[4], c0[4], c1[4];
#pragma unroll
            for (int ks = 0; ks < 4; ++ks) {
                a0[ks] = vtr(lds + L_B + wid * 4096 + ks * 1024 + tb); a1[ks] = vtr(lds + L_B + wid * 4096 + ks * 1024 + 512 + tb);
                b0[ks] = vtr(lds + L_XW + ks * 1024 + tb); b1[ks] = vtr(lds + L_XW + ks * 1024 + 512 + tb);
                c0[ks] = vtr(lds + L_XW + 4096 + ks * 1024 + tb); c1[ks] = vtr(lds + L_XW + 4096 + ks * 1024 + 512 + tb);
            }
            __builtin_amdgcn_sched_barrier(0);
#pragma unroll
            for (int ks = 0; ks < 4; ++ks) {
                const bf16x8 a = {a0[ks][0], a0[ks][1], a0[ks][2], a0[ks][3], a1[ks][0], a1[ks][1], a1[ks][2], a1[ks][3]};
                const bf16x8 bb = {b0[ks][0], b0[ks][1], b0[ks][2], b0[ks][3], b1[ks][0], b1[ks][1], b1[ks][2], b1[ks][3]};
                const bf16x8 cc = {c0[ks][0], c0[ks][1], c0[ks][2], c0[ks][3], c1[ks][0], c1[ks][1], c1[ks][2], c1[ks][3]};
                hacc0 = __builtin_amdgcn_mfma_f32_32x32x16_bf16(a, bb, hacc0, 0, 0, 0);
                hacc1 = __builtin_amdgcn_mfma_f32_32x32x16_bf16(a, cc, hacc1, 0, 0, 0);
            }
#pragma unroll
            for (int q4 = 0; q4 < 4; ++q4) {
                const int n0 = 32 * wid + 8 * q4 + 4 * hi;
                u32x2 w0, w1; w0.x = cvtpk(hacc0[4 * q4 + 0], hacc0[4 * q4 + 1]); w0.y = cvtpk(hacc0[4 * q4 + 2], hacc0[4 * q4 + 3]);
                w1.x = cvtpk(hacc1[4 * q4 + 0], hacc1[4 * q4 + 1]); w1.y = cvtpk(hacc1[4 * q4 + 2], hacc1[4 * q4 + 3]);
                *(SC_LAS u32x2*)(lds + L_H + r32 * 256 + (((n0 >> 3) ^ (r32 & 15)) << 4) + (n0 & 7) * 2) = w0;
                *(SC_LAS u32x2*)(lds + L_H + (32 + r32) * 256 + (((n0 >> 3) ^ (r32 & 15)) << 4) + (n0 & 7) * 2) = w1;
            }
        }
        SC_BAR();
        {
            const SC_LAS float* yr = (const SC_LAS float*)(lds + L_Y) + orow * 68 + ocg * 8;
            const f32x4 y0 = *(const SC_LAS f32x4*)yr, y1 = *(const SC_LAS f32x4*)(yr + 4);
            float yv[8];
#pragma unroll
            for (int i = 0; i < 4; ++i) {
                const float ya = (i < 2) ? y0[2 * i] : y1[2 * i - 4], yb = (i < 2) ? y0[2 * i + 1] : y1[2 * i - 3];
                yv[2 * i] = (ya + dsk * lo16(xcur[i])) * lo16(zcur[i]); yv[2 * i + 1] = (yb + dsk * hi16(xcur[i])) * hi16(zcur[i]);
            }
            float ss = 0.f;
#pragma unroll
            for (int i = 0; i < 8; ++i) ss += yv[i] * yv[i];
            ss = xl_sum8(ss);
            if (ocg == 0) P.ssqp[(rowb + t0 + orow) * 32 + h] = ss;
            u32x4 w; w.x = cvtpk(yv[0], yv[1]); w.y = cvtpk(yv[2], yv[3]); w.z = cvtpk(yv[4], yv[5]); w.w = cvtpk(yv[6], yv[7]);
            if (!P.dry) *(u32x4*)(P.zp + (rowb + t0 + orow) * 2048 + h * 64 + ocg * 8) = w;
        }
    }
    __syncthreads();
#undef SC_LOAD
}
}
namespace mk {
#define GAS __attribute__((address_space(1)))
#define LAS __attribute__((address_space(3)))
typedef unsigned short bf16;
typedef unsigned v4u __attribute__((ext_vector_type(4)));
typedef float f32x4 __attribute__((ext_vector_type(4)));
typedef GAS unsigned gu32;
#define RLX_AGENT __ATOMIC_RELAXED, __HIP_MEMORY_SCOPE_AGENT
constexpr int NWAVES = 8;
constexpr int M = 16384, D = 1024, SEQ = 2048, NB = 8;
constexpr int SSD_NP = 5376, SSD_IN = 5152, SSD_DI = 2048, SSD_LD = 5120;
constexpr int AT_IN = 3072, DFF = 2816;
constexpr size_t MiB = 1u << 20;
constexpr size_t WS_CTL = 0, CTL_ZERO_BYTES = 64 * 1024;
constexpr size_t WS_CONST = 64 * 1024;
constexpr size_t WS_SSQ = 1 * MiB;
constexpr size_t WS_ROPE = 2 * MiB;
constexpr size_t WS_DT = 3 * MiB;
constexpr size_t WS_SSQP = 5 * MiB;
constexpr size_t WS_CP = 1 * MiB + 512 * 1024;
constexpr size_t WS_W = 7 * MiB;
constexpr size_t W_SSD_IN = 0, W_SSD_IN_SZ = (size_t)SSD_NP * D * 2;
constexpr size_t W_SSD_OUT = W_SSD_IN + 2 * W_SSD_IN_SZ, W_SSD_OUT_SZ = (size_t)D * SSD_DI * 2;
constexpr size_t W_AT_IN = W_SSD_OUT + 2 * W_SSD_OUT_SZ, W_AT_IN_SZ = (size_t)AT_IN * D * 2;
constexpr size_t W_AT_OUT = W_AT_IN + 2 * W_AT_IN_SZ, W_AT_OUT_SZ = (size_t)D * D * 2;
constexpr size_t W_UP = W_AT_OUT + 2 * W_AT_OUT_SZ, W_UP_SZ = (size_t)2 * DFF * D * 2;
constexpr size_t W_DOWN = W_UP + 4 * W_UP_SZ, W_DOWN_SZ = (size_t)D * DFF * 2;
constexpr size_t W_TOTAL = W_DOWN + 4 * W_DOWN_SZ;
constexpr size_t WS_XB = ((WS_W + W_TOTAL + MiB - 1) / MiB) * MiB;
constexpr size_t XB_PAD_FRONT = 4 * D * 2, XB_BYTES = (size_t)(M + 260) * D * 2;
constexpr size_t WS_BIG = ((WS_XB + XB_BYTES + MiB - 1) / MiB) * MiB;
constexpr size_t BIG_BYTES = (size_t)M * SSD_LD * 2;
constexpr size_t WS_DBG = WS_BIG + BIG_BYTES;
constexpr size_t WS_END = WS_DBG + (size_t)M * D * 2;
static_assert(WS_END <= 352 * MiB, "workspace map exceeds the guaranteed 352 MiB");
constexpr int CW_BAR = 1024;
constexpr int RING_BYTES = 131072, EPI_OFF = RING_BYTES, EPI_BYTES = 26624, MISC_OFF = EPI_OFF + EPI_BYTES;
constexpr int LDS_BYTES = 158720;
static_assert(MISC_OFF + 1024 <= LDS_BYTES && attn::LDS_BYTES <= RING_BYTES && scan::LDS_BYTES <= RING_BYTES, "LDS map");

#define LDS_WAIT() asm volatile("s_waitcnt lgkmcnt(0)" ::: "memory")
__device__ __forceinline__ unsigned f2bf(float f) { unsigned u = __builtin_bit_cast(unsigned, f); return (u + 0x7fffu + ((u >> 16) & 1u)) >> 16; }
__device__ __forceinline__ unsigned pk2(float lo, float hi) { return f2bf(lo) | (f2bf(hi) << 16); }
template <bool F16> __device__ __forceinline__ unsigned pk2x(float lo, float hi) { if constexpr (F16) return epi::pk_f16(lo, hi); else return pk2(lo, hi); }

#define XB_TMO      128
#define XB_XCNT(j)  (256  + 64 * (j))
#define XB_XSUB(j)  (1280 + 64 * (j))
#define XB_XGEN(j)  (2304 + 64 * (j))
#define XB_TOP      3328
#define XB_TOPGEN   3392
#define XCD_BAR_WORDS 3456
#define XB_SPIN_CAP (1u << 20)
__device__ __forceinline__ unsigned xb_ld(unsigned* p)              { return __hip_atomic_load(p, __ATOMIC_RELAXED, __HIP_MEMORY_SCOPE_AGENT); }
__device__ __forceinline__ unsigned xb_add(unsigned* p, unsigned v) { return __hip_atomic_fetch_add(p, v, __ATOMIC_RELAXED, __HIP_MEMORY_SCOPE_AGENT); }
__device__ __forceinline__ unsigned xb_xcc_id() { return (unsigned)__builtin_amdgcn_s_getreg((3 << 11) | 20) & 0xFu; }
#define XB_SPIN(cond, bar) do { unsigned _sp = 0; while (cond) { __builtin_amdgcn_s_sleep(1); \
    if ((++_sp & 255u) == 0u) { if (xb_ld(&(bar)[XB_TMO])) break; if (_sp > XB_SPIN_CAP) { atomicAdd(&(bar)[XB_TMO], 1u); break; } } } } while (0)
struct XcdBarrier { unsigned* bar; unsigned x; volatile LAS unsigned* st; };
__device__ __forceinline__ XcdBarrier xcd_barrier_post(unsigned* bar, volatile LAS unsigned* st, bool leader) {
    XcdBarrier b; b.bar = bar; b.x = xb_xcc_id(); b.st = st;
    if (leader) (void)xb_add(&bar[XB_XCNT(b.x)], 1u);
    return b;
}
__device__ __forceinline__ void xcd_barrier_complete(unsigned* bar, unsigned x, unsigned& nloc, unsigned& nx) {
    const unsigned G = gridDim.x * gridDim.y * gridDim.z;
    unsigned sum, cnt, mine, sp = 0u;
    for (;;) {
        sum = 0u; cnt = 0u; mine = 0u;
#pragma unroll
        for (unsigned j = 0; j < 16; ++j) { const unsigned c = xb_ld(&bar[XB_XCNT(j)]); sum += c; cnt += (c > 0u) ? 1u : 0u; mine = (j == x) ? c : mine; }
        if (sum == G) break;
        __builtin_amdgcn_s_sleep(1);
        if ((++sp & 255u) == 0u) { if (xb_ld(&bar[XB_TMO])) break; if (sp > XB_SPIN_CAP) { atomicAdd(&bar[XB_TMO], 1u); break; } }
    }
    nloc = mine > 0u ? mine : 1u; nx = cnt > 0u ? cnt : 1u;
}
__device__ __forceinline__ void xcd_barrier(const XcdBarrier& b, const int wave_s) {
    asm volatile("s_waitcnt vmcnt(0)" ::: "memory");
    __syncthreads();
    if (wave_s == 0 && HW_LANE() == 0) {
        unsigned* bar = b.bar; asm volatile("" : "+s"(bar));
        __builtin_amdgcn_s_waitcnt(0);
        unsigned nloc = b.st[0], nx = b.st[1];
        if (nloc == 0u) { xcd_barrier_complete(bar, b.x, nloc, nx); b.st[0] = nloc; b.st[1] = nx; }
        const unsigned old = xb_add(&bar[XB_XSUB(b.x)], 1u);
        const unsigned gen = old / nloc;
        if (old + 1u == (gen + 1u) * nloc) {
            __builtin_amdgcn_fence(__ATOMIC_RELEASE, "agent");
            asm volatile("s_waitcnt vmcnt(0)" ::: "memory");
            const unsigned og = xb_add(&bar[XB_TOP], 1u);
            const unsigned tg = og / nx;
            if (og + 1u == (tg + 1u) * nx) xb_add(&bar[XB_TOPGEN], 1u);
            else XB_SPIN(xb_ld(&bar[XB_TOPGEN]) == tg, bar);
            __builtin_amdgcn_fence(__ATOMIC_ACQUIRE, "agent");
            xb_add(&bar[XB_XGEN(b.x)], 1u);
            asm volatile("s_waitcnt vmcnt(0)" ::: "memory");
        } else {
            XB_SPIN(xb_ld(&bar[XB_XGEN(b.x)]) == gen, bar);
            __builtin_amdgcn_fence(__ATOMIC_ACQUIRE, "agent");
            asm volatile("s_waitcnt vmcnt(0)" ::: "memory");
        }
    }
    __syncthreads();
}

__device__ __forceinline__ unsigned long long ldarg(LAS unsigned long long* AP, int i) {
    asm volatile("" : "+s"(i));
    const unsigned long long v = AP[i];
    return ((unsigned long long)(unsigned)__builtin_amdgcn_readfirstlane((int)(v >> 32)) << 32) | (unsigned long long)(unsigned)__builtin_amdgcn_readfirstlane((int)v);
}
struct Args { const void* in[25]; float* out; unsigned char* ws; int ph_lo, ph_hi; int dbg, pad; };

__device__ __forceinline__ float wave_sum(float v) {
    return xl_sum64(v);
}
template <bool F16  , class RowMap>
__device__ __forceinline__ void transpose_item(const float* W, int K, int N, const float* gain, int gmask, float gscale, bf16* WT, const RowMap& rm, LAS float* scr, int item, int item2, int lane) {
    const int nblk = N / 32, rs = lane >> 3, c4 = lane & 7, c = lane & 7;
    f32x4 va[8], vb[8]; float ga[8], gb[8];
    const int kA = 64 * (item / nblk), nA = 32 * (item % nblk);
    const int it2 = item2 < 0 ? item : item2; const int kB = 64 * (it2 / nblk), nB = 32 * (it2 % nblk);
#pragma unroll
    for (int i = 0; i < 8; ++i) { const int kk = 8 * i + rs; va[i] = *(const f32x4*)(W + (size_t)(kA + kk) * N + nA + 4 * c4); ga[i] = gain ? gain[(kA + kk) & gmask] * gscale : 1.0f; }
    if (item2 >= 0) {
#pragma unroll
        for (int i = 0; i < 8; ++i) { const int kk = 8 * i + rs; vb[i] = *(const f32x4*)(W + (size_t)(kB + kk) * N + nB + 4 * c4); gb[i] = gain ? gain[(kB + kk) & gmask] * gscale : 1.0f; }
    }
#pragma unroll
    for (int h = 0; h < 2; ++h) {
        if (h == 1 && item2 < 0) break;
        const int k0 = h ? kB : kA, n0 = h ? nB : nA;
#pragma unroll
        for (int i = 0; i < 8; ++i) { const int kk = 8 * i + rs; LAS float* d = scr + kk * 33 + 4 * c4; const f32x4 v = h ? vb[i] : va[i]; const float g = h ? gb[i] : ga[i]; d[0] = v[0] * g; d[1] = v[1] * g; d[2] = v[2] * g; d[3] = v[3] * g; }
        LDS_WAIT(); asm volatile("" ::: "memory");
#pragma unroll
        for (int j = 0; j < 4; ++j) { const int n = (lane >> 3) + 8 * j; const LAS float* sp = scr + (8 * c) * 33 + n;
            v4u o;
#ifndef W16_BF16_GRID
#define W16_BF16_GRID 1
#endif
#if W16_BF16_GRID
            if constexpr (F16) {
                float t_[8];
#pragma unroll
                for (int q_ = 0; q_ < 8; ++q_) t_[q_] = __builtin_bit_cast(float, f2bf(sp[q_ * 33]) << 16);
                o.x = epi::pk_f16(t_[0], t_[1]); o.y = epi::pk_f16(t_[2], t_[3]); o.z = epi::pk_f16(t_[4], t_[5]); o.w = epi::pk_f16(t_[6], t_[7]);
            } else
#endif
            { o.x = pk2x<F16>(sp[0 * 33], sp[1 * 33]); o.y = pk2x<F16>(sp[2 * 33], sp[3 * 33]); o.z = pk2x<F16>(sp[4 * 33], sp[5 * 33]); o.w = pk2x<F16>(sp[6 * 33], sp[7 * 33]); }
            *(GAS v4u*)(WT + (size_t)rm(n0 + n) * K + k0 + 8 * c) = o; }
        LDS_WAIT(); asm volatile("" ::: "memory");
    }
}
struct RowId { __device__ __forceinline__ int operator()(int n) const { return n; } };
struct RowUp { __device__ __forceinline__ int operator()(int n) const { const int u = n >= DFF, ch = u ? n - DFF : n; return (ch >> 7) * 256 + u * 128 + (ch & 127); } };

__global__ void __launch_bounds__(NWAVES * 64, 2) mega_fwd(Args args) {
    extern __shared__ __attribute__((aligned(16))) unsigned char lds_raw[];
    LAS unsigned char* lds = (LAS unsigned char*)lds_raw;
    volatile LAS unsigned* MISC = (volatile LAS unsigned*)(lds + MISC_OFF);
    const int G = gridDim.x; const int bx = blockIdx.x; const int vcu = (G % 8 == 0) ? (bx % 8) * (G / 8) + bx / 8 : bx;
    gu32* ctl = (gu32*)(args.ws + WS_CTL);
    const int wave_s = __builtin_amdgcn_readfirstlane((int)threadIdx.x >> 6);
    if (wave_s == 0) MISC[HW_LANE()] = 0u;
    __syncthreads();
    XcdBarrier bar = xcd_barrier_post((unsigned*)ctl + CW_BAR, MISC + 8, wave_s == 0 && HW_LANE() == 0);
#define GRID_BAR() xcd_barrier(bar, wave_s)
    LAS unsigned long long* AP = (LAS unsigned long long*)(lds + MISC_OFF + 256);
    if (wave_s == 0 && HW_LANE() < 27) AP[HW_LANE()] = ((const unsigned long long*)&args)[HW_LANE()];
    __syncthreads();
#define ARGP(T, i) ((T)(GAS void*)ldarg(AP, i))
#define x_in   ARGP(const float*, 0)
#define pos    ARGP(const int*, 1)
#define nmg    ARGP(const float*, 2)
#define nfg    ARGP(const float*, 3)
#define s_inw  ARGP(const float*, 4)
#define s_cw   ARGP(const float*, 5)
#define s_cb   ARGP(const float*, 6)
#define s_dtb  ARGP(const float*, 7)
#define s_alog ARGP(const float*, 8)
#define s_d    ARGP(const float*, 9)
#define s_ng   ARGP(const float*, 10)
#define s_ow   ARGP(const float*, 11)
#define a_inw  ARGP(const float*, 12)
#define a_qg   ARGP(const float*, 13)
#define a_kg   ARGP(const float*, 14)
#define a_lq1  ARGP(const float*, 15)
#define a_lk1  ARGP(const float*, 16)
#define a_lq2  ARGP(const float*, 17)
#define a_lk2  ARGP(const float*, 18)
#define a_sg   ARGP(const float*, 19)
#define a_ow   ARGP(const float*, 20)
#define f_uw   ARGP(const float*, 21)
#define f_cw   ARGP(const float*, 22)
#define f_cb   ARGP(const float*, 23)
#define f_dw   ARGP(const float*, 24)
#define xout   ARGP(float*, 25)
#define ws     ARGP(unsigned char*, 26)
#define cst    ((float*)(ws + WS_CONST))
#define SSQ    ((float*)(ws + WS_SSQ))
#define ROPE   ((float*)(ws + WS_ROPE))
#define DT     ((float*)(ws + WS_DT))
#define SSQP   ((float*)(ws + WS_SSQP))
#define Wb     ((bf16*)(ws + WS_W))
#define XB     ((bf16*)(ws + WS_XB + XB_PAD_FRONT))
#define BIG    ((bf16*)(ws + WS_BIG))
#define XLO    ((bf16*)(ws + WS_DBG))
#define CPT    ((float*)(ws + WS_CP))
#define ZPL    ((bf16*)(ws + WS_BIG))
#define XBCPL  ((bf16*)(ws + WS_BIG + (size_t)M * SSD_DI * 2))
#define CONV_MATRIX(kind_, idx_, worker_, nworkers_) do { \
        int tid_ = wave_s * 64 + HW_LANE(); asm volatile("" : "+v"(tid_)); const int lane_ = tid_ & 63, wave_ = wave_s; \
        LAS float* scr_ = (LAS float*)(lds + wave_ * 16384); const int j_ = (idx_); \
        constexpr int I_SI = (D / 64) * (SSD_IN / 32), I_SO = (SSD_DI / 64) * (D / 32), I_AI = (D / 64) * (AT_IN / 32), I_AO = (D / 64) * (D / 32), I_UP = (D / 64) * (2 * DFF / 32), I_DN = (DFF / 64) * (D / 32); \
        if ((kind_) == 0) { for (int it = (worker_); it < I_SI; it += 2 * (nworkers_)) transpose_item<(RES_F16 != 0)>(s_inw + (size_t)j_ * D * SSD_IN, D, SSD_IN, nmg + (2 * j_) * D, 1023, 1.0f, (bf16*)((char*)Wb + W_SSD_IN + j_ * W_SSD_IN_SZ), RowId(), scr_, it, (it + (nworkers_) < I_SI) ? it + (nworkers_) : -1, lane_); \
            v4u* p_ = (v4u*)((char*)Wb + W_SSD_IN + j_ * W_SSD_IN_SZ + (size_t)SSD_IN * D * 2); const int n16_ = (SSD_NP - SSD_IN) * D * 2 / 16; \
            unsigned z_ = 0u; asm volatile("" : "+v"(z_)); for (int i = (worker_) * 64 + lane_; i < n16_; i += (nworkers_) * 64) p_[i] = (v4u){z_, z_, z_, z_}; } \
        else if ((kind_) == 1) { for (int it = (worker_); it < I_SO; it += 2 * (nworkers_)) transpose_item<false>(s_ow + (size_t)j_ * SSD_DI * D, SSD_DI, D, s_ng + j_ * SSD_DI, 2047, 1.0f, (bf16*)((char*)Wb + W_SSD_OUT + j_ * W_SSD_OUT_SZ), RowId(), scr_, it, (it + (nworkers_) < I_SO) ? it + (nworkers_) : -1, lane_); } \
        else if ((kind_) == 2) { for (int it = (worker_); it < I_AI; it += 2 * (nworkers_)) transpose_item<(RES_F16 != 0)>(a_inw + (size_t)j_ * D * AT_IN, D, AT_IN, nmg + (2 * j_ + 1) * D, 1023, 1.0f, (bf16*)((char*)Wb + W_AT_IN + j_ * W_AT_IN_SZ), RowId(), scr_, it, (it + (nworkers_) < I_AI) ? it + (nworkers_) : -1, lane_); } \
        else if ((kind_) == 3) { const float li_ = 0.8f - 0.6f * expf(-0.3f * (float)(2 * j_ + 1)); \
            for (int it = (worker_); it < I_AO; it += 2 * (nworkers_)) transpose_item<false>(a_ow + (size_t)j_ * D * D, D, D, a_sg + j_ * 128, 127, 1.0f - li_, (bf16*)((char*)Wb + W_AT_OUT + j_ * W_AT_OUT_SZ), RowId(), scr_, it, (it + (nworkers_) < I_AO) ? it + (nworkers_) : -1, lane_); } \
        else if ((kind_) == 4) { for (int it = (worker_); it < I_UP; it += 2 * (nworkers_)) transpose_item<(RES_F16 != 0)>(f_uw + (size_t)j_ * D * 2 * DFF, D, 2 * DFF, nfg + j_ * D, 1023, 1.0f, (bf16*)((char*)Wb + W_UP + j_ * W_UP_SZ), RowUp(), scr_, it, (it + (nworkers_) < I_UP) ? it + (nworkers_) : -1, lane_); } \
        else { for (int it = (worker_); it < I_DN; it += 2 * (nworkers_)) transpose_item<false>(f_dw + (size_t)j_ * DFF * D, DFF, D, nullptr, 0, 1.0f, (bf16*)((char*)Wb + W_DOWN + j_ * W_DOWN_SZ), RowId(), scr_, it, (it + (nworkers_) < I_DN) ? it + (nworkers_) : -1, lane_); } \
    } while (0)
#define RUN_FILL(fid_, nwg_, part_) do { const int idle0_ = (nwg_) % G; if (bx >= idle0_ && idle0_ > 0) { \
        const int wk_ = (bx - idle0_) * NWAVES + wave_s, nwk_ = (G - idle0_) * NWAVES; \
          \
        unsigned long long code_ = (part_) == 0 ? ((fid_) == 0 ? 0xff1040ull : (fid_) == 1 ? 0xff51ull : (fid_) == 2 ? 0xff11ull : (fid_) == 3 ? 0xff42ull : 0xff53ull) \
                                                : ((fid_) == 0 ? 0xff302050ull : (fid_) == 1 ? 0xff41ull : (fid_) == 2 ? 0xff01ull : (fid_) == 3 ? 0xff312152ull : 0xff43ull); \
        for (;;) { const int e_ = (int)(code_ & 0xffu); if (e_ == 0xff) break; code_ >>= 8; CONV_MATRIX(e_ >> 4, e_ & 15, wk_, nwk_); } } } while (0)
    const int lo = args.ph_lo, hi = args.ph_hi;
    int phase = 0;
#define IN_PHASE() (phase >= lo && phase < hi)
#define END_PHASE(ty) do { if (IN_PHASE() && phase + 1 < hi) GRID_BAR(); ++phase; } while (0)
#ifndef PROBE_EPI_MODE
#define PROBE_EPI_MODE 0
#endif
#ifdef PROBE_DUP
#define REP_BEGIN(ty) _Pragma("unroll") for (int rep_ = ((ty) == PROBE_DUP ? 0 : 1); rep_ < 2; ++rep_) { const int dry = (rep_ == 0);
#define REP_END() if (dry) GRID_BAR(); }
#else
#define REP_BEGIN(ty) { const int dry = 0;
#define REP_END() }
#endif

    if (IN_PHASE()) { REP_BEGIN(0)
        int tid = wave_s * 64 + HW_LANE(); asm volatile("" : "+v"(tid));
        const int lane = tid & 63, wave = wave_s;
        LAS float* scr = (LAS float*)(lds + wave * 16384);
        const int gw = vcu * NWAVES + wave, NGW = G * NWAVES;
        CONV_MATRIX(0, 0, gw, NGW);
        { unsigned z_ = 0u; asm volatile("" : "+v"(z_));
          v4u* p = (v4u*)(ws + WS_XB); for (int i = vcu * 512 + tid; i < (int)(XB_PAD_FRONT / 16); i += G * 512) p[i] = (v4u){z_, z_, z_, z_};
          v4u* q = (v4u*)((char*)XB + (size_t)M * D * 2); for (int i = vcu * 512 + tid; i < 256 * D * 2 / 16; i += G * 512) q[i] = (v4u){z_, z_, z_, z_}; }
        for (int m = gw; m < M; m += NGW) {
            const f32x4* xr = (const f32x4*)(x_in + (size_t)m * D) + lane; float s = 0.f;
            unsigned long long* o8 = (unsigned long long*)(XB + (size_t)m * D) + lane;
#pragma unroll
            for (int j = 0; j < 4; ++j) { const f32x4 v = xr[64 * j]; s += (v[0] * v[0] + v[1] * v[1]) + (v[2] * v[2] + v[3] * v[3]); o8[64 * j] = (unsigned long long)pk2x<(RES_F16 != 0)>(v[0], v[1]) | ((unsigned long long)pk2x<(RES_F16 != 0)>(v[2], v[3]) << 32); }
            s = wave_sum(s);
            if (lane < 4) SSQ[(size_t)m * 4 + lane] = (lane == 0) ? s : 0.f;
            if (lane >= 16 && lane < 32) { const int i = lane & 7; const float invf = powf(500000.0f, -(float)(2 * i) / 16.0f); const float ang = (float)pos[m] * invf; ROPE[(size_t)m * 16 + (lane - 16)] = (lane < 24) ? cosf(ang) : sinf(ang); }
        }
        for (int i = vcu * 512 + tid; i < 2 * SSD_NP; i += G * 512) {
            const int j = i / SSD_NP, c = i % SSD_NP; float pb = 0.f, p0 = 0.f, p1 = 0.f, p2 = 0.f, p3 = 0.f;
            if (c < 2048) p3 = 1.f;
            else if (c < 5120) { const int ch = c - 2048; const float* w = s_cw + (size_t)j * 4 * 3072; pb = s_cb[(size_t)j * 3072 + ch]; p0 = w[ch]; p1 = w[3072 + ch]; p2 = w[2 * 3072 + ch]; p3 = w[3 * 3072 + ch]; }
            else if (c < 5152) { pb = s_dtb[j * 32 + (c - 5120)]; p3 = 1.f; }
            float* t = CPT + (size_t)j * 5 * SSD_NP; t[c] = pb; t[SSD_NP + c] = p0; t[2 * SSD_NP + c] = p1; t[3 * SSD_NP + c] = p2; t[4 * SSD_NP + c] = p3;
        }
        if (bx == 0 && wave == 0) {
            for (int j = 0; j < 2; ++j) {
                float mq = fabsf(a_qg[j * 64 + lane]), mkk = fabsf(a_kg[j * 64 + lane]);
                float d1 = a_lq1[j * 64 + lane] * a_lk1[j * 64 + lane], d2 = a_lq2[j * 64 + lane] * a_lk2[j * 64 + lane];
                mq = xl_max64(mq); mkk = xl_max64(mkk); d1 = xl_sum64(d1); d2 = xl_sum64(d2);
                const float li = 0.8f - 0.6f * expf(-0.3f * (float)(2 * j + 1));
                if (lane == 0) { cst[j] = mq * mkk * 64.0f * 0.125f * 1.4426950408889634f * 1.002f + 0.01f; cst[2 + j] = expf(d1) - expf(d2) + li; }
            }
        }
    REP_END() }
    END_PHASE(0);

    for (int layer = 0; layer < 4; ++layer) {
        const int j = layer >> 1;
        if ((layer & 1) == 0) {
            if (IN_PHASE()) { REP_BEGIN(1)
#ifdef PROBE_PLAIN_SSDIN
                if (dry) {
                    pg8::Gemm g0{XB, (const bf16*)((const char*)Wb + W_SSD_IN + j * W_SSD_IN_SZ), D, D, 256, 0};
                    pg8::StaticOrder S0; S0.init(64, 20, G, bx);
                    epi::EpiSsdIn E0{BIG, DT, s_dtb + j * 32, SSQ};
                    pg8::gemm_phase(lds, lds + EPI_OFF, g0, S0, E0, wave_s);
                } else
#endif
                {
                pg8::Gemm g{XB, (const bf16*)((const char*)Wb + W_SSD_IN + j * W_SSD_IN_SZ), D, D, 253, -3};
                pg8::StaticOrder S; S.init(65, SSD_NP / 256, G, bx);
                epi::EpiSsdConv E{ZPL, XBCPL, DT, SSQ, CPT + (size_t)j * 5 * SSD_NP, dry * PROBE_EPI_MODE};
#ifdef PROBE_NOFILL
                if (!dry || (PROBE_NOFILL & 1) == 0)
#endif
                { RUN_FILL(layer == 0 ? 0 : 3, 65 * (SSD_NP / 256), 0); } __syncthreads();
#ifdef PROBE_FILLONLY
                if (!dry)
#endif
                pg8::gemm_phase(lds, lds + EPI_OFF, g, S, E, wave_s);
#ifdef PROBE_NOFILL
                if (!dry || (PROBE_NOFILL & 2) == 0)
#endif
                { RUN_FILL(layer == 0 ? 0 : 3, 65 * (SSD_NP / 256), 1); }
                }
            REP_END() }
            END_PHASE(1);
            if (IN_PHASE()) { REP_BEGIN(2)
                scan::Params sp{XBCPL, ZPL, DT, s_alog + j * 32, s_d + j * 32, SSQP, dry};
                for (int u = vcu; u < NB * 32; u += G) scan::unit(sp, u >> 5, u & 31, (LAS char*)lds, wave_s);
            REP_END() }
            END_PHASE(2);
            if (IN_PHASE()) { REP_BEGIN(4)
                pg8::Gemm g{ZPL, (const bf16*)((const char*)Wb + W_SSD_OUT + j * W_SSD_OUT_SZ), SSD_DI, SSD_DI, 256, 0};
                pg8::StaticOrder S; S.init(M / 256, D / 256, G, bx);
                if (layer == 0) { epi::EpiResidualG<1> E{x_in, XB, XLO, SSQ, SSQP, dry}; pg8::gemm_phase(lds, lds + EPI_OFF, g, S, E, wave_s); }
                else { epi::EpiResidualG<0> E{nullptr, XB, XLO, SSQ, SSQP, dry}; pg8::gemm_phase(lds, lds + EPI_OFF, g, S, E, wave_s); }
            REP_END() }
            END_PHASE(4);
        } else {
            if (IN_PHASE()) { REP_BEGIN(5)
                pg8::Gemm g{XB, (const bf16*)((const char*)Wb + W_AT_IN + j * W_AT_IN_SZ), D, D, 256, 0};
                pg8::StaticOrder S; S.init(M / 256, AT_IN / 256, G, bx);
                epi::EpiQKV E{BIG, SSQ, a_qg + j * 64, a_kg + j * 64, ROPE};
                pg8::gemm_phase(lds, lds + EPI_OFF, g, S, E, wave_s);
            REP_END() }
            END_PHASE(5);
            if (IN_PHASE()) { REP_BEGIN(6)
                attn::Params ap{BIG, cst[j], cst[2 + j], dry};
                for (int pi = vcu; pi < 512; pi += G) {
                    const int bh = pi >> 3, s = pi & 7;
#ifdef PROBE_ATT_MODE
                    if (dry) { attn::unit<PROBE_ATT_MODE>(ap, bh >> 3, bh & 7, s, (LAS char*)lds, wave_s); attn::unit<PROBE_ATT_MODE>(ap, bh >> 3, bh & 7, 15 - s, (LAS char*)lds, wave_s); } else
#endif
                    { attn::unit(ap, bh >> 3, bh & 7, s, (LAS char*)lds, wave_s);
                      attn::unit(ap, bh >> 3, bh & 7, 15 - s, (LAS char*)lds, wave_s); }
                }
            REP_END() }
            END_PHASE(6);
            if (IN_PHASE()) { REP_BEGIN(7)
                pg8::Gemm g{BIG, (const bf16*)((const char*)Wb + W_AT_OUT + j * W_AT_OUT_SZ), AT_IN, D, 256, 0};
                pg8::StaticOrder S; S.init(M / 256, D / 256, G, bx);
                epi::EpiResidual<0> E{nullptr, nullptr, XB, XLO, SSQ, dry};
                pg8::gemm_phase(lds, lds + EPI_OFF, g, S, E, wave_s);
            REP_END() }
            END_PHASE(7);
        }
        if (IN_PHASE()) { REP_BEGIN(8)
            pg8::Gemm g{XB, (const bf16*)((const char*)Wb + W_UP + layer * W_UP_SZ), D, D, 254, -2};
            pg8::StaticOrder S; S.init(65, 2 * DFF / 256, G, bx);
            epi::EpiConvGate E{BIG, SSQ, f_cw + (size_t)layer * 3 * 2 * DFF, f_cb + (size_t)layer * 2 * DFF, dry * PROBE_EPI_MODE};
            if (layer < 3) { RUN_FILL(layer == 0 ? 1 : (layer == 1 ? 2 : 4), 65 * (2 * DFF / 256), 0); __syncthreads(); }
            pg8::gemm_phase(lds, lds + EPI_OFF, g, S, E, wave_s);
            if (layer < 3) RUN_FILL(layer == 0 ? 1 : (layer == 1 ? 2 : 4), 65 * (2 * DFF / 256), 1);
        REP_END() }
        END_PHASE(8);
        if (IN_PHASE()) { REP_BEGIN(9)
            pg8::Gemm g{BIG, (const bf16*)((const char*)Wb + W_DOWN + layer * W_DOWN_SZ), DFF, DFF, 256, 0};
            pg8::StaticOrder S; S.init(M / 256, D / 256, G, bx);
            if (layer == 3) { epi::EpiResidual<2> E{nullptr, xout, XB, XLO, SSQ, dry}; pg8::gemm_phase(lds, lds + EPI_OFF, g, S, E, wave_s); }
            else { epi::EpiResidual<0> E{nullptr, nullptr, XB, XLO, SSQ, dry}; pg8::gemm_phase(lds, lds + EPI_OFF, g, S, E, wave_s); }
        REP_END() }
        END_PHASE(9);
    }
#ifdef PROBE_EXTRA_BARS
    for (int i_ = 0; i_ < PROBE_EXTRA_BARS; ++i_) GRID_BAR();
#endif
}
#undef CONV_MATRIX
#undef RUN_FILL
#undef x_in
#undef pos
#undef nmg
#undef nfg
#undef s_inw
#undef s_cw
#undef s_cb
#undef s_dtb
#undef s_alog
#undef s_d
#undef s_ng
#undef s_ow
#undef a_inw
#undef a_qg
#undef a_kg
#undef a_lq1
#undef a_lk1
#undef a_lq2
#undef a_lk2
#undef a_sg
#undef a_ow
#undef f_uw
#undef f_cw
#undef f_cb
#undef f_dw
#undef xout
#undef ws
#undef cst
#undef SSQ
#undef ROPE
#undef DT
#undef SSQP
#undef Wb
#undef XB
#undef BIG
#undef XLO
#undef CPT
#undef ZPL
#undef XBCPL
#undef ARGP
constexpr int N_PHASES = 1 + 2 * 5 + 2 * 5;

static int g_grid = 0;
static void launch(void* const* d_in, float* d_out, void* d_ws, int ph_lo, int ph_hi, hipStream_t stream) {
    if (g_grid == 0) {
        int dev = 0, cus = 0;
        if (hipGetDevice(&dev) != hipSuccess || hipDeviceGetAttribute(&cus, hipDeviceAttributeMultiprocessorCount, dev) != hipSuccess) { fprintf(stderr, "device query failed\n"); g_grid = -1; return; }
        if (hipFuncSetAttribute((const void*)mega_fwd, hipFuncAttributeMaxDynamicSharedMemorySize, LDS_BYTES) != hipSuccess) { fprintf(stderr, "hipFuncSetAttribute failed\n"); g_grid = -1; return; }
        int per_cu = 0;
        (void)hipOccupancyMaxActiveBlocksPerMultiprocessor(&per_cu, (const void*)mega_fwd, NWAVES * 64, LDS_BYTES);
        (void)hipGetLastError();
        g_grid = cus;
        fprintf(stderr, "mega_fwd: %d CUs, occupancy query %d per CU\n", cus, per_cu);
    }
    if (g_grid < 0) return;
    (void)hipMemsetAsync((char*)d_ws + WS_CTL, 0, CTL_ZERO_BYTES, stream);
    Args a{};
    for (int i = 0; i < 25; ++i) a.in[i] = d_in[i];
    a.out = d_out; a.ws = (unsigned char*)d_ws; a.ph_lo = ph_lo; a.ph_hi = ph_hi;
    void* params[] = {&a};
    hipError_t e = hipLaunchCooperativeKernel((const void*)mega_fwd, dim3(g_grid), dim3(NWAVES * 64), params, LDS_BYTES, stream);
    if (e != hipSuccess) fprintf(stderr, "cooperative launch failed: %s (grid %d)\n", hipGetErrorString(e), g_grid);
}
}
extern "C" void kernel_launch(void* const* d_in, const int* in_sizes, int n_in, void* d_out, int out_size, void* d_ws, size_t ws_size, hipStream_t stream) {
    (void)in_sizes; (void)n_in; (void)out_size; (void)ws_size;
    mk::launch(d_in, (float*)d_out, d_ws, 0, mk::N_PHASES, stream);
}
```

Baseline: 2.479 ms.

## Batch many micro-optimizations across GEMM, attention, and SSD scan kernels

Several unrelated changes land together. The GEMM swizzle group width changes, and accumulator zeroing moves after the first async stage issue. The QKV epilogue prefetches rope, ssq and gain data into LDS. The scan double-buffers its chunk loads, uses exp2 with a second swizzled B copy in LDS, and vectorizes reads. The attention epilogue vectorizes its LDS traffic, weight streaming uses nontemporal loads, and the fill-work schedule is rebalanced to cover the last layer. The aim is to hide load latency and shave instruction overhead, at the cost of more LDS, extra barriers, and a changed fill schedule that has to stay correct.

New measurement: 2.350 ms, median of 2. 1.06x faster.

```diff
diff --git a/kernel.hip b/kernel.hip
--- a/kernel.hip
+++ b/kernel.hip
@@ -34,7 +34,7 @@
 typedef float f32x4 __attribute__((ext_vector_type(4)));
 typedef unsigned u32x4 __attribute__((ext_vector_type(4)));
 typedef unsigned u32x2 __attribute__((ext_vector_type(2)));
-constexpr int BM = 256, BK = 64, HALF = 128, HTB = HALF * BK * 2  , STAGE_BYTES = 8 * HTB, NXCD = 8, WGM = 8;
+constexpr int BM = 256, BK = 64, HALF = 128, HTB = HALF * BK * 2  , STAGE_BYTES = 8 * HTB, NXCD = 8, WGM = 4;
 
 __host__ __device__ __forceinline__ int lds_byte(int r, int c) { const int st = (r >> 4) * 2 + (c >> 5), rr = r & 15, cc = c & 31, ob = rr * 64 + cc * 2; return st * 1024 + (ob ^ (((ob >> 9) & 1) << 5)); }
 __host__ __device__ __forceinline__ void stage_rc(int b, int& R, int& C) { const int st = b / 1024, sb = b % 1024, swz = sb ^ (((sb >> 9) & 1) << 5); R = (st >> 1) * 16 + swz / 64; C = (st & 1) * 32 + (swz % 64) / 2; }
@@ -95,18 +95,19 @@
     if constexpr (Epi::PREFETCH) E.prefetch(cur, elds, wave_s);
     float zf = 0.f; if constexpr (!Epi::KGROUP) asm volatile("" : "+v"(zf));
     f32x4 acc[2][2][4][2];
-#pragma unroll
-    for (int a = 0; a < 2; ++a)
-#pragma unroll
-        for (int b = 0; b < 2; ++b)
-#pragma unroll
-            for (int m = 0; m < 4; ++m)
-#pragma unroll
-                for (int n = 0; n < 2; ++n) acc[a][b][m][n] = (f32x4){zf, zf, zf, zf};
     bf16x8 At[4][2], B0[2][2], B1[2][2];
     const char* cA = (const char*)g.A + ((long)cur.pm * g.a_stride + g.a_off) * (long)lda * 2; const char* cB = (const char*)g.Bt + (size_t)cur.pn * tstepB;
 #if PG8_SP2
     PG8_STAGE(PG8_SB(0, 0), cB, voffB); PG8_STAGE(PG8_SB(0, 1), cB + hstepB, voffB); PG8_STAGE(PG8_SA(0, 0), cA, voffA); PG8_STAGE(PG8_SA(0, 1), cA + hstepA, voffA);
+    __builtin_amdgcn_sched_barrier(0);
+#pragma unroll
+    for (int a = 0; a < 2; ++a)
+#pragma unroll
+        for (int b = 0; b < 2; ++b)
+#pragma unroll
+            for (int m = 0; m < 4; ++m)
+#pragma unroll
+                for (int n = 0; n < 2; ++n) acc[a][b][m][n] = (f32x4){zf, zf, zf, zf};
     if (wr == 1) PG8_BAR;
     PG8_WAIT_V(2); PG8_BAR;
     PG8_STAGE(PG8_SB(1, 0), cB + kstep, voffB); PG8_STAGE(PG8_SA(1, 0), cA + kstep, voffA); PG8_STAGE(PG8_SB(1, 1), cB + hstepB + kstep, voffB);
@@ -310,7 +311,7 @@
             float r[4];
 #pragma unroll
             for (int g = 0; g < 4; ++g) { const f32x4 a = p[2 * g], b = p[2 * g + 1]; r[g] = __builtin_amdgcn_rsqf((((a[0] + a[1]) + (a[2] + a[3])) + ((b[0] + b[1]) + (b[2] + b[3]))) * (1.0f / 512.0f) + EPS); }
-            *(EPI_LAS f32x4*)(elds + 4096 + t * 16) = (f32x4){r[0] / r[1], r[1] / r[2], r[2] / r[3], r[3]};
+            *(EPI_LAS f32x4*)(elds + 4096 + t * 16) = (f32x4){r[0] * __builtin_amdgcn_rcpf(r[1]), r[1] * __builtin_amdgcn_rcpf(r[2]), r[2] * __builtin_amdgcn_rcpf(r[3]), r[3]};
         }
     }
     __device__ __forceinline__ void kgroup(f32x4 (&acc)[2][2][4][2], int g, int wr, EPI_LAS unsigned char* elds) const {
@@ -367,20 +368,28 @@
 };
 
 struct EpiQKV {
-    static constexpr bool PERM = true, ROWIL = false, KGROUP = false, PREFETCH = false, AF16 = (RES_F16 != 0);
+    static constexpr bool PERM = true, ROWIL = false, KGROUP = false, PREFETCH = true, AF16 = (RES_F16 != 0);
     bf16_t* proj; const float* ssq; const float* qg; const float* kg; const float* rope;
+    __device__ __forceinline__ void prefetch(const Unit& u, EPI_LAS unsigned char* elds, int wave_s) const {
+        int l_ = HW_LANE(); asm volatile("" : "+v"(l_));
+        if (u.pn < 8) {
+#pragma unroll
+            for (int i = 0; i < 2; ++i) __builtin_amdgcn_global_load_lds((const unsigned*)(rope + (size_t)u.pm * 256 * 16 + (size_t)((wave_s * 2 + i) * 64 + l_) * 4), (EPI_LAS unsigned*)(elds + 8192 + (wave_s * 2 + i) * 1024), 16, 0, 0);
+        }
+        if (wave_s < 4) __builtin_amdgcn_global_load_lds((const unsigned*)(ssq + (size_t)(u.pm * 256 + wave_s * 64 + l_) * 4), (EPI_LAS unsigned*)(elds + 24576 + wave_s * 1024), 16, 0, 0);
+        else if (wave_s == 4 && l_ < 32) __builtin_amdgcn_global_load_lds((const unsigned*)((l_ < 16 ? qg : kg) + (l_ & 15) * 4), (EPI_LAS unsigned*)(elds + 28672), 16, 0, 0);
+    }
     __device__ __forceinline__ void operator()(f32x4 (&acc)[2][2][4][2], const Unit& u, int wr, int wc, EPI_LAS unsigned char* elds) const {
         int fr, fq; { int t_ = HW_LANE(); asm volatile("" : "+v"(t_)); fr = t_ & 15; fq = (t_ >> 4) & 3; }
         EPI_LAS float* P = (EPI_LAS float*)elds;
         EPI_LAS f32x4* RT = (EPI_LAS f32x4*)(elds + 8192);
         const bool isqk = u.pn < 8;
-        f32x4 rp_[2];
-        const int t_id = (wr * 4 + wc) * 64 + fq * 16 + fr;
-        if (isqk) {
-#pragma unroll
-            for (int i = 0; i < 2; ++i) rp_[i] = *(const f32x4*)(rope + (size_t)u.pm * 256 * 16 + (size_t)(t_id * 2 + i) * 4);
-        }
-        float rsv[2][4]; rstd8<16>(ssq, u.pm * 256 + wr * 64 + fr, false, rsv);
+        float rsv[2][4];
+        { const EPI_LAS f32x4* SS = (const EPI_LAS f32x4*)(elds + 24576) + wr * 64 + fr;
+#pragma unroll
+          for (int ai = 0; ai < 2; ++ai)
+#pragma unroll
+            for (int m = 0; m < 4; ++m) { const f32x4 a = SS[ai * 128 + m * 16]; rsv[ai][m] = __builtin_amdgcn_rsqf(((a[0] + a[1]) + (a[2] + a[3])) * (1.0f / DMODEL) + EPS); } }
 #pragma unroll
         for (int ai = 0; ai < 2; ++ai)
 #pragma unroll
@@ -398,12 +407,11 @@
                     }
                 }
             }
-        if (isqk) { RT[t_id * 2] = rp_[0]; RT[t_id * 2 + 1] = rp_[1]; }
         if (isqk) {
             asm volatile("s_waitcnt lgkmcnt(0)" ::: "memory"); __builtin_amdgcn_s_barrier(); asm volatile("" ::: "memory");
-            const float* g = (u.pn < 4) ? qg : kg;
+            const EPI_LAS float* g = (const EPI_LAS float*)(elds + 28672) + ((u.pn < 4) ? 0 : 64);
             const int d0 = 32 * (wc & 1) + 8 * fq;
-            const f32x4 g0 = *(const f32x4*)(g + d0), g1 = *(const f32x4*)(g + d0 + 4);
+            const f32x4 g0 = *(const EPI_LAS f32x4*)(g + d0), g1 = *(const EPI_LAS f32x4*)(g + d0 + 4);
             const float qs = (u.pn < 4) ? (1.4426950408889634f * 0.125f) : 1.0f;
             const bool dorope = (wc & 1) == 0;
 #pragma unroll
@@ -447,6 +455,7 @@
                         *(u32x4*)(proj + (size_t)row * 3072 + u.pn * 256 + bj * 128 + wc * 32 + 8 * fq) = w;
                     }
                 }
+            asm volatile("s_waitcnt lgkmcnt(0)" ::: "memory"); __builtin_amdgcn_s_barrier(); asm volatile("" ::: "memory");
         }
     }
 };
@@ -549,6 +558,23 @@
             asm volatile("s_waitcnt lgkmcnt(0)" ::: "memory"); __builtin_amdgcn_s_barrier(); asm volatile("" ::: "memory");
             return;
         }
+        if (u.pn < 8 && dry < 2) {
+#pragma unroll
+            for (int ai = 0; ai < 2; ++ai)
+#pragma unroll
+                for (int m = 0; m < 4; ++m) {
+                    const int trow = ai * 128 + wr * 64 + 4 * fr + m, row = R0 + trow;
+                    const bool valid = trow >= 3 && row < MROWS;
+#pragma unroll
+                    for (int bj = 0; bj < 2; ++bj) {
+                        const f32x4 o0 = silu4(acc[ai][bj][m][0]), o1 = silu4(acc[ai][bj][m][1]);
+                        u32x4 w; w.x = cvt_pk_bf16(o0[0], o0[1]); w.y = cvt_pk_bf16(o0[2], o0[3]); w.z = cvt_pk_bf16(o1[0], o1[1]); w.w = cvt_pk_bf16(o1[2], o1[3]);
+                        if (valid) *(u32x4*)(zp + (size_t)row * 2048 + u.pn * 256 + bj * 128 + wc * 32 + 8 * fq) = w;
+                    }
+                }
+            asm volatile("s_waitcnt lgkmcnt(0)" ::: "memory"); __builtin_amdgcn_s_barrier(); asm volatile("" ::: "memory");
+            return;
+        }
         if (fr == 15) {
 #pragma unroll
             for (int ai = 0; ai < 2; ++ai)
@@ -669,6 +695,7 @@
 constexpr int LDS_BYTES = L_OST + 4 * 8192;
 __device__ __forceinline__ int crow(int r, int hi) { return (r & 3) + 8 * (r >> 2) + 4 * hi; }
 __device__ __forceinline__ unsigned cvtpk(float lo, float hi) { typedef float f2 __attribute__((ext_vector_type(2))); typedef __bf16 b2 __attribute__((ext_vector_type(2))); f2 v = {lo, hi}; b2 b = __builtin_convertvector(v, b2); return __builtin_bit_cast(unsigned, b); }
+__device__ __forceinline__ float fadd_s(float a, float b) { float r; asm volatile("v_add_f32_e32 %0, %1, %2" : "=v"(r) : "v"(a), "v"(b)); return r; }
 __device__ __forceinline__ s16x4 vtr(const AT_LAS char* p) { typedef short v4 __attribute__((ext_vector_type(4))); return __builtin_bit_cast(s16x4, __builtin_amdgcn_ds_read_tr16_b64_v4i16((AT_LAS v4*)p)); }
 
 struct Params { bf16_t* qkv; float mb; float lam; int dry; };
@@ -742,7 +769,10 @@
             __builtin_amdgcn_sched_barrier(0);
             float sacc0 = 0.f, sacc1 = 0.f;
 #pragma unroll
-            for (int r = 0; r < 16; ++r) { if (MODE != 1) { p0[r] = __builtin_amdgcn_exp2f(p0[r]); p1[r] = __builtin_amdgcn_exp2f(p1[r]); } sacc0 += p0[r]; sacc1 += p1[r]; }
+            for (int r = 0; r < 16; ++r) { if (MODE != 1) { p0[r] = __builtin_amdgcn_exp2f(p0[r]); p1[r] = __builtin_amdgcn_exp2f(p1[r]); } }
+            __builtin_amdgcn_sched_barrier(0);
+#pragma unroll
+            for (int r = 0; r < 16; ++r) { sacc0 = fadd_s(sacc0, p0[r]); sacc1 = fadd_s(sacc1, p1[r]); }
             lsum += sacc0 + sacc1;
             u32x4 pw[4];
 #pragma unroll
@@ -769,12 +799,12 @@
     const float sc = comp ? P.lam : 1.0f;
 #pragma unroll
     for (int r = 0; r < 16; ++r) rl[r] = sc * __builtin_amdgcn_rcpf(wsf[crow(r, hi)]);
-    AT_LAS float* X = (AT_LAS float*)(lds + L_X) + w4 * 4096 + lane;
+    AT_LAS f32x4* X4 = (AT_LAS f32x4*)(lds + L_X) + w4 * 1024 + lane;
     if (comp == 1) {
 #pragma unroll
         for (int bk = 0; bk < 4; ++bk)
 #pragma unroll
-            for (int r = 0; r < 16; ++r) X[(bk * 16 + r) * 64] = o[bk][r] * rl[r];
+            for (int q = 0; q < 4; ++q) X4[(bk * 4 + q) * 64] = (f32x4){o[bk][4 * q] * rl[4 * q], o[bk][4 * q + 1] * rl[4 * q + 1], o[bk][4 * q + 2] * rl[4 * q + 2], o[bk][4 * q + 3] * rl[4 * q + 3]};
     }
     __syncthreads();
     if (comp == 0) {
@@ -784,7 +814,9 @@
 #pragma unroll
         for (int bk = 0; bk < 4; ++bk)
 #pragma unroll
-            for (int r = 0; r < 16; ++r) { const float v = o[bk][r] * rl[r] - X[(bk * 16 + r) * 64]; o[bk][r] = v; ss[r] += v * v; }
+            for (int q = 0; q < 4; ++q) { const f32x4 x4 = X4[(bk * 4 + q) * 64];
+#pragma unroll
+                for (int e = 0; e < 4; ++e) { const int r = 4 * q + e; const float v = o[bk][r] * rl[r] - x4[e]; o[bk][r] = v; ss[r] += v * v; } }
 #pragma unroll
         for (int r = 0; r < 16; ++r) {
             float s = ss[r];
@@ -820,7 +852,8 @@
 constexpr int L_H = 57344;
 constexpr int L_Y = 73728;
 constexpr int L_S = L_Y + 64 * 68 * 4;
-constexpr int LDS_BYTES = L_S + 32 * 1024;
+constexpr int L_B2 = L_S + 32 * 1024;
+constexpr int LDS_BYTES = L_B2 + 16384;
 __device__ __forceinline__ unsigned cvtpk(float lo, float hi) { typedef float f2 __attribute__((ext_vector_type(2))); typedef __bf16 b2 __attribute__((ext_vector_type(2))); f2 v = {lo, hi}; b2 b = __builtin_convertvector(v, b2); return __builtin_bit_cast(unsigned, b); }
 typedef short s16x4 __attribute__((ext_vector_type(4)));
 __device__ __forceinline__ s16x4 vtr(const SC_LAS char* p) { typedef short v4 __attribute__((ext_vector_type(4))); return __builtin_bit_cast(s16x4, __builtin_amdgcn_ds_read_tr16_b64_v4i16((SC_LAS v4*)p)); }
@@ -839,15 +872,19 @@
     unsigned zu = 0u; asm volatile("" : "+v"(zu));
     {
         const int lane_ = tid & 63;
+        float dt4[4];
+#pragma unroll
+        for (int q = 0; q < 4; ++q) dt4[q] = P.dt[(rowb + (wid * 4 + q) * 64 + lane_) * 32 + h];
+        __builtin_amdgcn_sched_barrier(0);
 #pragma unroll
         for (int q = 0; q < 4; ++q) {
             const int cc = wid * 4 + q;
-            const float dtv = P.dt[(rowb + cc * 64 + lane_) * 32 + h];
+            const float dtv = dt4[q];
             float acs = dtv * a_h;
             acs = xl_scan64(acs);
             const float last = __builtin_bit_cast(float, __builtin_amdgcn_readlane(__builtin_bit_cast(int, acs), 63));
             SC_LAS float* sc = (SC_LAS float*)(lds + L_S) + cc * 256;
-            sc[lane_] = dtv; sc[64 + lane_] = acs; sc[128 + lane_] = __expf(last - acs); sc[192 + lane_] = __expf(acs);
+            sc[lane_] = dtv; sc[64 + lane_] = acs * 1.4426950408889634f  ; sc[128 + lane_] = __expf(last - acs); sc[192 + lane_] = __expf(acs);
         }
     }
     for (int i = tid; i < 16384 / 16; i += 512) *(SC_LAS u32x4*)(lds + L_H + i * 16) = (u32x4){zu, zu, zu, zu};
@@ -855,14 +892,15 @@
 #pragma unroll
     for (int r = 0; r < 16; ++r) { hacc0[r] = 0.f; hacc1[r] = 0.f; }
     const int tid0 = tid;
-    u32x4 xr, zr, br[2], cr[2];
-#define SC_LOAD(t0_, XR, ZR) do { const int t_ = tid0; const size_t r1 = rowb + (t0_) + (t_ >> 3); \
+    u32x4 xrA, zrA, brA[2], crA[2], xrB, zrB, brB[2], crB[2];
+#define SC_LOAD(t0_, XR, ZR, BR, CR) do { const int t_ = tid0; const size_t r1 = rowb + (t0_) + (t_ >> 3); \
         XR = *(const u32x4*)(P.xbc + r1 * 3072 + h * 64 + (t_ & 7) * 8); ZR = *(const u32x4*)(P.zp + r1 * 2048 + h * 64 + (t_ & 7) * 8); \
         _Pragma("unroll") for (int i = 0; i < 2; ++i) { const int p_ = t_ + 512 * i; const size_t r2 = rowb + (t0_) + (p_ >> 4); \
-            br[i] = *(const u32x4*)(P.xbc + r2 * 3072 + 2048 + g * 128 + (p_ & 15) * 8); cr[i] = *(const u32x4*)(P.xbc + r2 * 3072 + 2560 + g * 128 + (p_ & 15) * 8); } } while (0)
-    SC_LOAD(0, xr, zr);
+            BR[i] = *(const u32x4*)(P.xbc + r2 * 3072 + 2048 + g * 128 + (p_ & 15) * 8); CR[i] = *(const u32x4*)(P.xbc + r2 * 3072 + 2560 + g * 128 + (p_ & 15) * 8); } } while (0)
+    SC_LOAD(0, xrA, zrA, brA, crA);
+    SC_LOAD(CH, xrB, zrB, brB, crB);
     __syncthreads();
-    for (int c = 0; c < SEQ / CH; ++c) {
+    auto chunk = [&](const int c, u32x4& xr, u32x4& zr, u32x4 (&br)[2], u32x4 (&cr)[2]) __attribute__((always_inline)) {
         const int t0 = c * CH;
         int tid = tid0; asm volatile("" : "+v"(tid));
         const int lane = tid & 63, r32 = lane & 31, hi = lane >> 5, fr = lane & 15, fq = lane >> 4;
@@ -878,10 +916,11 @@
 #pragma unroll
             for (int i = 0; i < 2; ++i) { const int p = tid + 512 * i, l = p >> 4, c16 = p & 15;
                 *(SC_LAS u32x4*)(lds + L_B + (c16 >> 2) * 4096 + img_off(l) + (c16 & 3) * 16) = br[i];
+                *(SC_LAS u32x4*)(lds + L_B2 + l * 256 + ((c16 ^ (l & 15)) << 4)) = br[i];
                 *(SC_LAS u32x4*)(lds + L_C + l * 256 + ((c16 ^ (l & 15)) << 4)) = cr[i]; }
         }
         const u32x4 xcur = xr, zcur = zr;
-        if (c + 1 < SEQ / CH) SC_LOAD(t0 + CH, xr, zr);
+        if (c + 2 < SEQ / CH) SC_LOAD(t0 + 2 * CH, xr, zr, br, cr);
         SC_BAR();
         f32x16 yacc;
 #pragma unroll
@@ -897,7 +936,7 @@
 #pragma unroll
             for (int ks = 0; ks < 8; ++ks) {
                 const int chk = 2 * ks + hi;
-                fa[ks] = *(const SC_LAS bf16x8*)(lds + L_B + (chk >> 2) * 4096 + img_off(srow) + (chk & 3) * 16);
+                fa[ks] = *(const SC_LAS bf16x8*)(lds + L_B2 + srow * 256 + ((chk ^ (srow & 15)) << 4));
                 fb[ks] = *(const SC_LAS bf16x8*)(lds + L_C + lrow * 256 + ((chk ^ (lrow & 15)) << 4));
             }
             __builtin_amdgcn_sched_barrier(0);
@@ -908,8 +947,10 @@
             for (int q4 = 0; q4 < 4; ++q4) {
                 const int s0 = 32 * si + 8 * q4 + 4 * hi;
                 float gv[4];
-#pragma unroll
-                for (int e = 0; e < 4; ++e) { const int sidx = s0 + e; gv[e] = (sidx <= lrow) ? cb[4 * q4 + e] * __expf(al - s_acs[sidx]) : 0.f; }
+                const f32x4 a4 = *(const SC_LAS f32x4*)(s_acs + s0);
+#pragma unroll
+                for (int e = 0; e < 4; ++e) { const int sidx = s0 + e; const float ev = __builtin_amdgcn_exp2f(al - a4[e]) * cb[4 * q4 + e];
+                    gv[e] = __builtin_bit_cast(float, __builtin_bit_cast(unsigned, ev) & ((sidx <= lrow) ? 0xffffffffu : 0u)); }
                 u32x2 w; w.x = cvtpk(gv[0], gv[1]); w.y = cvtpk(gv[2], gv[3]);
                 *(SC_LAS u32x2*)(lds + L_G + lrow * 128 + (((s0 >> 3) ^ (lrow & 7)) << 4) + (s0 & 7) * 2) = w;
             }
@@ -929,7 +970,9 @@
         SC_BAR();
         if (wid >= 4) {
 #pragma unroll
-            for (int r = 0; r < 16; ++r) yacc[r] *= s_ea[32 * yli + (r & 3) + 8 * (r >> 2) + 4 * hi];
+            for (int q = 0; q < 4; ++q) { const f32x4 e4 = *(const SC_LAS f32x4*)(s_ea + 32 * yli + 8 * q + 4 * hi);
+#pragma unroll
+                for (int e = 0; e < 4; ++e) yacc[4 * q + e] *= e4[e]; }
             const int lrow = 32 * yli + r32;
             const int tbn = ((lane >> 4) & 1) * 32 + (lane & 3) * 8 + hi * 512 + ((lane & 15) >> 2) * 64;
             bf16x8 ga[4]; s16x4 xb0[4], xb1[4];
@@ -950,7 +993,7 @@
 #pragma unroll
             for (int r = 0; r < 16; ++r) ((SC_LAS float*)(lds + L_Y))[(32 * yli + (r & 3) + 8 * (r >> 2) + 4 * hi) * 68 + 32 * ypi + r32] = yacc[r];
         } else {
-            const float cd = __expf(s_acs[63]);
+            const float cd = __builtin_amdgcn_exp2f(s_acs[63]);
 #pragma unroll
             for (int r = 0; r < 16; ++r) { hacc0[r] *= cd; hacc1[r] *= cd; }
             const int tb = ((lane >> 4) & 1) * 32 + (lane & 3) * 8 + (4 * hi + ((lane & 15) >> 2)) * 64;
@@ -997,7 +1040,8 @@
             u32x4 w; w.x = cvtpk(yv[0], yv[1]); w.y = cvtpk(yv[2], yv[3]); w.z = cvtpk(yv[4], yv[5]); w.w = cvtpk(yv[6], yv[7]);
             if (!P.dry) *(u32x4*)(P.zp + (rowb + t0 + orow) * 2048 + h * 64 + ocg * 8) = w;
         }
-    }
+    };
+    for (int c = 0; c < SEQ / CH; c += 2) { chunk(c, xrA, zrA, brA, crA); chunk(c + 1, xrB, zrB, brB, crB); }
     __syncthreads();
 #undef SC_LOAD
 }
@@ -1038,9 +1082,9 @@
 constexpr size_t WS_END = WS_DBG + (size_t)M * D * 2;
 static_assert(WS_END <= 352 * MiB, "workspace map exceeds the guaranteed 352 MiB");
 constexpr int CW_BAR = 1024;
-constexpr int RING_BYTES = 131072, EPI_OFF = RING_BYTES, EPI_BYTES = 26624, MISC_OFF = EPI_OFF + EPI_BYTES;
-constexpr int LDS_BYTES = 158720;
-static_assert(MISC_OFF + 1024 <= LDS_BYTES && attn::LDS_BYTES <= RING_BYTES && scan::LDS_BYTES <= RING_BYTES, "LDS map");
+constexpr int RING_BYTES = 131072, EPI_OFF = RING_BYTES, EPI_BYTES = 30720, MISC_OFF = EPI_OFF + EPI_BYTES;
+constexpr int LDS_BYTES = 162816;
+static_assert(MISC_OFF + 1024 <= LDS_BYTES && attn::LDS_BYTES <= RING_BYTES && scan::LDS_BYTES <= MISC_OFF  , "LDS map");
 
 #define LDS_WAIT() asm volatile("s_waitcnt lgkmcnt(0)" ::: "memory")
 __device__ __forceinline__ unsigned f2bf(float f) { unsigned u = __builtin_bit_cast(unsigned, f); return (u + 0x7fffu + ((u >> 16) & 1u)) >> 16; }
@@ -1125,10 +1169,10 @@
     const int kA = 64 * (item / nblk), nA = 32 * (item % nblk);
     const int it2 = item2 < 0 ? item : item2; const int kB = 64 * (it2 / nblk), nB = 32 * (it2 % nblk);
 #pragma unroll
-    for (int i = 0; i < 8; ++i) { const int kk = 8 * i + rs; va[i] = *(const f32x4*)(W + (size_t)(kA + kk) * N + nA + 4 * c4); ga[i] = gain ? gain[(kA + kk) & gmask] * gscale : 1.0f; }
+    for (int i = 0; i < 8; ++i) { const int kk = 8 * i + rs; va[i] = __builtin_nontemporal_load((const f32x4*)(W + (size_t)(kA + kk) * N + nA + 4 * c4));     ga[i] = gain ? gain[(kA + kk) & gmask] * gscale : 1.0f; }
     if (item2 >= 0) {
 #pragma unroll
-        for (int i = 0; i < 8; ++i) { const int kk = 8 * i + rs; vb[i] = *(const f32x4*)(W + (size_t)(kB + kk) * N + nB + 4 * c4); gb[i] = gain ? gain[(kB + kk) & gmask] * gscale : 1.0f; }
+        for (int i = 0; i < 8; ++i) { const int kk = 8 * i + rs; vb[i] = __builtin_nontemporal_load((const f32x4*)(W + (size_t)(kB + kk) * N + nB + 4 * c4)); gb[i] = gain ? gain[(kB + kk) & gmask] * gscale : 1.0f; }
     }
 #pragma unroll
     for (int h = 0; h < 2; ++h) {
@@ -1230,8 +1274,9 @@
 #define RUN_FILL(fid_, nwg_, part_) do { const int idle0_ = (nwg_) % G; if (bx >= idle0_ && idle0_ > 0) { \
         const int wk_ = (bx - idle0_) * NWAVES + wave_s, nwk_ = (G - idle0_) * NWAVES; \
           \
-        unsigned long long code_ = (part_) == 0 ? ((fid_) == 0 ? 0xff1040ull : (fid_) == 1 ? 0xff51ull : (fid_) == 2 ? 0xff11ull : (fid_) == 3 ? 0xff42ull : 0xff53ull) \
-                                                : ((fid_) == 0 ? 0xff302050ull : (fid_) == 1 ? 0xff41ull : (fid_) == 2 ? 0xff01ull : (fid_) == 3 ? 0xff312152ull : 0xff43ull); \
+          \
+        unsigned long long code_ = (part_) == 0 ? ((fid_) == 0 ? 0xff1040ull : (fid_) == 1 ? 0xff20ull : (fid_) == 2 ? 0xff1151ull : (fid_) == 3 ? 0xff42ull : (fid_) == 4 ? 0xff21ull : 0xffull) \
+                                                : ((fid_) == 0 ? 0xff50ull : (fid_) == 1 ? 0xff3041ull : (fid_) == 2 ? 0xff01ull : (fid_) == 3 ? 0xff52ull : (fid_) == 4 ? 0xff3143ull : 0xff53ull); \
         for (;;) { const int e_ = (int)(code_ & 0xffu); if (e_ == 0xff) break; code_ >>= 8; CONV_MATRIX(e_ >> 4, e_ & 15, wk_, nwk_); } } } while (0)
     const int lo = args.ph_lo, hi = args.ph_hi;
     int phase = 0;
@@ -1261,7 +1306,7 @@
             const f32x4* xr = (const f32x4*)(x_in + (size_t)m * D) + lane; float s = 0.f;
             unsigned long long* o8 = (unsigned long long*)(XB + (size_t)m * D) + lane;
 #pragma unroll
-            for (int j = 0; j < 4; ++j) { const f32x4 v = xr[64 * j]; s += (v[0] * v[0] + v[1] * v[1]) + (v[2] * v[2] + v[3] * v[3]); o8[64 * j] = (unsigned long long)pk2x<(RES_F16 != 0)>(v[0], v[1]) | ((unsigned long long)pk2x<(RES_F16 != 0)>(v[2], v[3]) << 32); }
+            for (int j = 0; j < 4; ++j) { const f32x4 v = __builtin_nontemporal_load(xr + 64 * j);     s += (v[0] * v[0] + v[1] * v[1]) + (v[2] * v[2] + v[3] * v[3]); o8[64 * j] = (unsigned long long)pk2x<(RES_F16 != 0)>(v[0], v[1]) | ((unsigned long long)pk2x<(RES_F16 != 0)>(v[2], v[3]) << 32); }
             s = wave_sum(s);
             if (lane < 4) SSQ[(size_t)m * 4 + lane] = (lane == 0) ? s : 0.f;
             if (lane >= 16 && lane < 32) { const int i = lane & 7; const float invf = powf(500000.0f, -(float)(2 * i) / 16.0f); const float ang = (float)pos[m] * invf; ROPE[(size_t)m * 16 + (lane - 16)] = (lane < 24) ? cosf(ang) : sinf(ang); }
@@ -1360,9 +1405,9 @@
             pg8::Gemm g{XB, (const bf16*)((const char*)Wb + W_UP + layer * W_UP_SZ), D, D, 254, -2};
             pg8::StaticOrder S; S.init(65, 2 * DFF / 256, G, bx);
             epi::EpiConvGate E{BIG, SSQ, f_cw + (size_t)layer * 3 * 2 * DFF, f_cb + (size_t)layer * 2 * DFF, dry * PROBE_EPI_MODE};
-            if (layer < 3) { RUN_FILL(layer == 0 ? 1 : (layer == 1 ? 2 : 4), 65 * (2 * DFF / 256), 0); __syncthreads(); }
+            { RUN_FILL(layer == 0 ? 1 : (layer == 1 ? 2 : (layer == 2 ? 4 : 5)), 65 * (2 * DFF / 256), 0); __syncthreads(); }
             pg8::gemm_phase(lds, lds + EPI_OFF, g, S, E, wave_s);
-            if (layer < 3) RUN_FILL(layer == 0 ? 1 : (layer == 1 ? 2 : 4), 65 * (2 * DFF / 256), 1);
+            RUN_FILL(layer == 0 ? 1 : (layer == 1 ? 2 : (layer == 2 ? 4 : 5)), 65 * (2 * DFF / 256), 1);
         REP_END() }
         END_PHASE(8);
         if (IN_PHASE()) { REP_BEGIN(9)
```
